# Kernel optimization log

Measured on AMD Instinct MI355X. Metric: run time of the kernel, lower is better.

Reference implementation:

```python
"""Hybrid bidirectional encoder trunk: DEPTH layers, each with four parallel token mixers
(differential attention, multi-head latent attention, GQA with 2-D axial rotary, dilated
sliding-window mixture) on one shared pre-RMSNorm input, merged by per-channel sigmoid gates,
then an output projection; a squared-ReLU MLP; and a gated per-layer input embedding.
The same weights are applied to two request groups.
Inputs : x_prompt (BATCH, SEQ, D_MODEL), x_sample (DEC_BATCH, DEC_SEQ, D_MODEL),
         p_prompt (DEPTH, BATCH, SEQ, 256), p_sample (DEPTH, DEC_BATCH, DEC_SEQ, 256), weights.
Outputs: (y_prompt (BATCH, SEQ, D_MODEL), y_sample (DEC_BATCH, DEC_SEQ, D_MODEL)).
"""
import math
import jax, jax.numpy as jnp
from jax import lax
import numpy as np

D_MODEL = 2048
BATCH = 1
SEQ = 8192
DEPTH = 2
DEC_BATCH = 16
DEC_SEQ = 2048

PLE_DIM = 256
GRID_W = 64
QBLK = 128
N_BRANCH = 4
H_A = 4
DK_A = 64
DV_A = 128
H_B = 4
Q_RANK_B = 512
KV_RANK_B = 512
DN_B = 128
DR_B = 64
DV_B = 128
H_C = 4
KV_C = 2
DH_C = 128
H_D = 4
DH_D = 128
DILATIONS = ((128, 1), (512, 4), (2048, 16))
N_DIL = 3
BRANCH_W = 512
D_FF = 4 * D_MODEL
N_BUCKETS = 32
REL_MAX_DIST = 1024
N_BIAS_HEADS = H_A + N_DIL * H_D
ROPE_THETA = 10000.0
NORM_EPS = 1e-6
NEG_INF = -1e30
IN_SIZES = (H_A * 2 * DK_A, H_A * 2 * DK_A, H_A * DV_A,
            Q_RANK_B, KV_RANK_B, DR_B,
            H_C * DH_C, KV_C * DH_C, KV_C * DH_C,
            N_DIL * H_D * DH_D, H_D * DH_D, H_D * DH_D)
IN_SPLITS = tuple(int(s) for s in np.cumsum(IN_SIZES)[:-1])
IN_WIDTH = int(sum(IN_SIZES))


def rms_norm(x, g):
    xf = x.astype(jnp.float32)
    y = xf * lax.rsqrt(jnp.mean(xf * xf, axis=-1, keepdims=True) + NORM_EPS)
    return (y * g).astype(x.dtype)


def rel_bucket(rel):
    half = N_BUCKETS // 2
    exact = half // 2
    n = jnp.abs(rel)
    nf = jnp.maximum(n, 1).astype(jnp.float32)
    large = exact + (jnp.log(nf / exact) / math.log(REL_MAX_DIST / exact) * (half - exact)).astype(jnp.int32)
    large = jnp.minimum(large, half - 1)
    return jnp.where(rel > 0, half, 0) + jnp.where(n < exact, n, large)


def rope(x, pos):
    d = x.shape[-1]
    half = d // 2
    inv = jnp.power(ROPE_THETA, -2.0 * jnp.arange(half, dtype=jnp.float32) / d)
    ang = pos[:, None] * inv[None, :]
    cos = jnp.cos(ang)[:, None, :]
    sin = jnp.sin(ang)[:, None, :]
    x1 = x[..., :half].astype(jnp.float32)
    x2 = x[..., half:].astype(jnp.float32)
    return jnp.concatenate([x1 * cos - x2 * sin, x2 * cos + x1 * sin], axis=-1).astype(x.dtype)


def axial_rope(x, row, col):
    half = x.shape[-1] // 2
    return jnp.concatenate([rope(x[..., :half], row), rope(x[..., half:], col)], axis=-1)


def dense_attention(q, k, v, bias_tbl, scale):
    B, S, Hk, G, dk = q.shape
    T = k.shape[1]
    nb = S // QBLK
    qb = q.reshape(B, nb, QBLK, Hk, G, dk).transpose(1, 0, 2, 3, 4, 5)
    kpos = jnp.arange(T, dtype=jnp.int32)

    def one(args):
        qblk, idx = args
        s = jnp.einsum('bqhgd,bkhd->bhgqk', qblk, k, preferred_element_type=jnp.float32) * scale
        if bias_tbl is not None:
            qpos = idx * QBLK + jnp.arange(QBLK, dtype=jnp.int32)
            bucket = rel_bucket(kpos[None, :] - qpos[:, None])
            s = s + bias_tbl[bucket].transpose(2, 3, 0, 1)
        p = jax.nn.softmax(s, axis=-1)
        return jnp.einsum('bhgqk,bkhd->bqhgd', p.astype(v.dtype), v)

    o = lax.map(one, (qb, jnp.arange(nb, dtype=jnp.int32)))
    return o.transpose(1, 0, 2, 3, 4, 5).reshape(B, S, Hk, G, v.shape[-1])


def dilated_band_attention(q, k, v, window, dil, bias_tbl, scale):
    B, S, H, d = q.shape
    half = window // (2 * dil)
    L = S // dil
    nb = -(-L // half)
    Lp = nb * half

    def to_sub(x):
        return x.reshape(B, L, dil, H, x.shape[-1]).transpose(0, 2, 1, 3, 4)

    qs = jnp.pad(to_sub(q), ((0, 0), (0, 0), (0, Lp - L), (0, 0), (0, 0))).reshape(B, dil, nb, half, H, d)

    def key_blocks(x):
        xp = jnp.pad(to_sub(x), ((0, 0), (0, 0), (half, Lp - L + half), (0, 0), (0, 0)))
        xb = xp.reshape(B, dil, nb + 2, half, H, x.shape[-1])
        return jnp.concatenate([xb[:, :, :-2], xb[:, :, 1:-1], xb[:, :, 2:]], axis=3)

    kb = key_blocks(k)
    vb = key_blocks(v)
    s = jnp.einsum('brnqhd,brnkhd->brnhqk', qs, kb, preferred_element_type=jnp.float32) * scale
    qi = jnp.arange(half, dtype=jnp.int32)[:, None]
    kj = jnp.arange(3 * half, dtype=jnp.int32)[None, :]
    rel = kj - half - qi
    bias = bias_tbl[rel_bucket(rel * dil)].transpose(2, 0, 1)
    kpos = (jnp.arange(nb, dtype=jnp.int32)[:, None] - 1) * half + kj
    valid = (kpos >= 0) & (kpos < L)
    mask = (jnp.abs(rel) <= half)[None] & valid[:, None, :]
    s = jnp.where(mask[:, None], s + bias, NEG_INF)
    lse = jax.nn.logsumexp(s, axis=-1)
    p = jnp.exp(s - lse[..., None])
    o = jnp.einsum('brnhqk,brnkhd->brnqhd', p.astype(v.dtype), vb)
    o = o.reshape(B, dil, Lp, H, d)[:, :, :L].transpose(0, 2, 1, 3, 4).reshape(B, S, H, d)
    lse = lse.transpose(0, 1, 2, 4, 3).reshape(B, dil, Lp, H)[:, :, :L].transpose(0, 2, 1, 3).reshape(B, S, H)
    return o, lse


def diff_attention(aq, ak, av, q_g, k_g, lq1, lk1, lq2, lk2, out_g, bias_tbl, lam_init):
    B, S, _ = aq.shape
    q = rms_norm(aq.reshape(B, S, H_A, 2, DK_A), q_g)
    k = rms_norm(ak.reshape(B, S, H_A, 2, DK_A), k_g)
    v = av.reshape(B, S, H_A, DV_A)
    tbl = bias_tbl[:, :, None]
    o1 = dense_attention(q[:, :, :, 0, None], k[:, :, :, 0], v, tbl, DK_A ** -0.5)
    o2 = dense_attention(q[:, :, :, 1, None], k[:, :, :, 1], v, tbl, DK_A ** -0.5)
    lam = (jnp.exp(jnp.sum(lq1.astype(jnp.float32) * lk1.astype(jnp.float32)))
           - jnp.exp(jnp.sum(lq2.astype(jnp.float32) * lk2.astype(jnp.float32))) + lam_init)
    o = (o1 - lam.astype(o1.dtype) * o2)[:, :, :, 0]
    o = rms_norm(o, out_g) * (1.0 - lam_init)
    return o.reshape(B, S, H_A * DV_A)


def latent_attention(cq, ckv, kr, cq_g, ckv_g, w_uq, w_ukv, q_g, k_g, pos):
    B, S, _ = cq.shape
    q = (rms_norm(cq, cq_g) @ w_uq).reshape(B, S, H_B, DN_B + DR_B)
    kv = (rms_norm(ckv, ckv_g) @ w_ukv).reshape(B, S, H_B, DN_B + DV_B)
    k_nope = kv[..., :DN_B]
    v = kv[..., DN_B:]
    k = jnp.concatenate([k_nope, jnp.broadcast_to(kr[:, :, None, :], (B, S, H_B, DR_B))], axis=-1)
    q = rms_norm(q, q_g)
    k = rms_norm(k, k_g)
    q = jnp.concatenate([q[..., :DN_B], rope(q[..., DN_B:], pos)], axis=-1)
    k = jnp.concatenate([k[..., :DN_B], rope(k[..., DN_B:], pos)], axis=-1)
    o = dense_attention(q[:, :, :, None], k, v, None, (DN_B + DR_B) ** -0.5)
    return o.reshape(B, S, H_B * DV_B)


def axial_gqa(cq, ck, cv, q_g, k_g, row, col):
    B, S, _ = cq.shape
    q = axial_rope(rms_norm(cq.reshape(B, S, H_C, DH_C), q_g), row, col)
    k = axial_rope(rms_norm(ck.reshape(B, S, KV_C, DH_C), k_g), row, col)
    v = cv.reshape(B, S, KV_C, DH_C)
    o = dense_attention(q.reshape(B, S, KV_C, H_C // KV_C, DH_C), k, v, None, DH_C ** -0.5)
    return o.reshape(B, S, H_C * DH_C)


def dilated_mixture(dq, dk, dv, q_g, k_g, bias_tbl):
    B, S, _ = dq.shape
    q = rms_norm(dq.reshape(B, S, N_DIL, H_D, DH_D), q_g)
    k = rms_norm(dk.reshape(B, S, H_D, DH_D), k_g)
    v = dv.reshape(B, S, H_D, DH_D)
    outs = []
    lses = []
    for g, (window, dil) in enumerate(DILATIONS):
        o, l = dilated_band_attention(q[:, :, g], k, v, window, dil,
                                      bias_tbl[:, g * H_D:(g + 1) * H_D], DH_D ** -0.5)
        outs.append(o)
        lses.append(l)
    w = jax.nn.softmax(jnp.stack(lses), axis=0)
    o = jnp.einsum('gbsh,gbshd->bshd', w.astype(v.dtype), jnp.stack(outs))
    return o.reshape(B, S, H_D * DH_D)


def setup_inputs(seed: int = 0) -> dict:
    key = jax.random.key(seed)
    ks = iter(jax.random.split(key, 40))
    f32 = jnp.float32

    def nrm(shape, scale):
        return jax.random.normal(next(ks), shape, f32) * scale

    def gain(shape):
        return 1.0 + 0.1 * jax.random.normal(next(ks), shape, f32)

    return {
        'x_prompt': nrm((BATCH, SEQ, D_MODEL), 1.0),
        'x_sample': nrm((DEC_BATCH, DEC_SEQ, D_MODEL), 1.0),
        'p_prompt': nrm((DEPTH, BATCH, SEQ, PLE_DIM), 1.0),
        'p_sample': nrm((DEPTH, DEC_BATCH, DEC_SEQ, PLE_DIM), 1.0),
        'rel_bias': nrm((N_BUCKETS, N_BIAS_HEADS), 0.5),
        'norm_mix': gain((DEPTH, D_MODEL)),
        'w_in': nrm((DEPTH, D_MODEL, IN_WIDTH), D_MODEL ** -0.5),
        'a_q_norm': gain((DEPTH, DK_A)),
        'a_k_norm': gain((DEPTH, DK_A)),
        'a_lambda_q1': nrm((DEPTH, DK_A), 0.1),
        'a_lambda_k1': nrm((DEPTH, DK_A), 0.1),
        'a_lambda_q2': nrm((DEPTH, DK_A), 0.1),
        'a_lambda_k2': nrm((DEPTH, DK_A), 0.1),
        'a_out_norm': gain((DEPTH, DV_A)),
        'b_cq_norm': gain((DEPTH, Q_RANK_B)),
        'b_ckv_norm': gain((DEPTH, KV_RANK_B)),
        'b_w_uq': nrm((DEPTH, Q_RANK_B, H_B * (DN_B + DR_B)), Q_RANK_B ** -0.5),
        'b_w_ukv': nrm((DEPTH, KV_RANK_B, H_B * (DN_B + DV_B)), KV_RANK_B ** -0.5),
        'b_q_norm': gain((DEPTH, DN_B + DR_B)),
        'b_k_norm': gain((DEPTH, DN_B + DR_B)),
        'c_q_norm': gain((DEPTH, DH_C)),
        'c_k_norm': gain((DEPTH, DH_C)),
        'd_q_norm': gain((DEPTH, DH_D)),
        'd_k_norm': gain((DEPTH, DH_D)),
        'w_gate': nrm((DEPTH, N_BRANCH, D_MODEL, D_MODEL), D_MODEL ** -0.5),
        'w_branch': nrm((DEPTH, N_BRANCH, BRANCH_W, D_MODEL), BRANCH_W ** -0.5),
        'w_out': nrm((DEPTH, D_MODEL, D_MODEL), D_MODEL ** -0.5),
        'norm_ffn': gain((DEPTH, D_MODEL)),
        'w_ff1': nrm((DEPTH, D_MODEL, D_FF), D_MODEL ** -0.5),
        'w_ff2': nrm((DEPTH, D_FF, D_MODEL), D_FF ** -0.5),
        'norm_ple': gain((DEPTH, D_MODEL)),
        'w_ple_gate': nrm((DEPTH, D_MODEL, D_MODEL), D_MODEL ** -0.5),
        'w_ple_proj': nrm((DEPTH, PLE_DIM, D_MODEL), PLE_DIM ** -0.5),
    }


def reference(x_prompt, x_sample, p_prompt, p_sample, rel_bias, norm_mix, w_in,
              a_q_norm, a_k_norm, a_lambda_q1, a_lambda_k1, a_lambda_q2, a_lambda_k2, a_out_norm,
              b_cq_norm, b_ckv_norm, b_w_uq, b_w_ukv, b_q_norm, b_k_norm,
              c_q_norm, c_k_norm, d_q_norm, d_k_norm,
              w_gate, w_branch, w_out, norm_ffn, w_ff1, w_ff2,
              norm_ple, w_ple_gate, w_ple_proj):
    bias_a = rel_bias[:, :H_A]
    bias_d = rel_bias[:, H_A:]

    def trunk(x, p):
        B, S, _ = x.shape
        rows = S // GRID_W
        pos = jnp.arange(S, dtype=jnp.float32)
        row = jnp.repeat(jnp.arange(rows, dtype=jnp.float32), GRID_W)
        col = jnp.tile(jnp.arange(GRID_W, dtype=jnp.float32), rows)
        for i in range(DEPTH):
            lam_init = 0.8 - 0.6 * math.exp(-0.3 * i)
            h = rms_norm(x, norm_mix[i])
            (aq, ak, av, bcq, bckv, bkr, cq, ck, cv, dq, dk, dv) = jnp.split(h @ w_in[i], IN_SPLITS, axis=-1)
            branches = (
                diff_attention(aq, ak, av, a_q_norm[i], a_k_norm[i], a_lambda_q1[i], a_lambda_k1[i],
                               a_lambda_q2[i], a_lambda_k2[i], a_out_norm[i], bias_a, lam_init),
                latent_attention(bcq, bckv, bkr, b_cq_norm[i], b_ckv_norm[i], b_w_uq[i], b_w_ukv[i],
                                 b_q_norm[i], b_k_norm[i], pos),
                axial_gqa(cq, ck, cv, c_q_norm[i], c_k_norm[i], row, col),
                dilated_mixture(dq, dk, dv, d_q_norm[i], d_k_norm[i], bias_d),
            )
            merged = jax.nn.sigmoid(h @ w_gate[i, 0]) * (branches[0] @ w_branch[i, 0])
            for b in range(1, N_BRANCH):
                merged = merged + jax.nn.sigmoid(h @ w_gate[i, b]) * (branches[b] @ w_branch[i, b])
            x = x + merged @ w_out[i]
            h2 = rms_norm(x, norm_ffn[i])
            x = x + jnp.square(jax.nn.relu(h2 @ w_ff1[i])) @ w_ff2[i]
            h3 = rms_norm(x, norm_ple[i])
            x = x + jax.nn.sigmoid(h3 @ w_ple_gate[i]) * (p[i] @ w_ple_proj[i])
        return x

    y_prompt = trunk(x_prompt, p_prompt)
    y_sample = trunk(x_sample, p_sample)
    return (y_prompt, y_sample)
```

## Files before the change

### kernel.hip

```cpp
#include <hip/hip_runtime.h>
#include <hip/hip_cooperative_groups.h>
#include <cstdio>
#include <cstdint>
namespace cg = cooperative_groups;

#ifndef COOP
#define COOP 1
#endif
#ifndef ATTN_V2
#define ATTN_V2 1
#endif

#define LAS __attribute__((address_space(3)))
typedef unsigned short bf16_t;
typedef short bf16x8 __attribute__((ext_vector_type(8)));
typedef float f32x4 __attribute__((ext_vector_type(4)));
typedef float f32x16 __attribute__((ext_vector_type(16)));
typedef unsigned u32x4 __attribute__((ext_vector_type(4)));
typedef unsigned u32x2 __attribute__((ext_vector_type(2)));
typedef float f32x4u __attribute__((ext_vector_type(4), aligned(4)));

constexpr int DM = 2048, TALL = 40960, TP = 8192, SS = 2048;
constexpr int NP = 5120;
constexpr int TCM = 24576;
constexpr int NVT = 1280;
constexpr int DFF = 8192;
constexpr int PC_AQ = 0, PC_AK = 512, PC_BCQ = 1024, PC_BCKV = 1536, PC_CQ = 2048, PC_CK = 2560, PC_DQ = 2816, PC_DK = 4352, PC_BKR = 4864;
constexpr float LOG2E = 1.4426950408889634f;
constexpr float EPS = 1e-6f;
constexpr int TABA_N = 16384, TABA_OFF = 8192, TABD_N = 2304, TABD_OFF = 1152;

constexpr size_t MiB = 1u << 20;
constexpr size_t WS_CTL = 0;
constexpr size_t WS_TABA = 64 * 1024;
constexpr size_t WS_TABD = 384 * 1024;
constexpr size_t WS_SS = 512 * 1024;
constexpr size_t WS_W = 1 * MiB;
constexpr size_t WO_IN = 0;
constexpr size_t WO_INV = WO_IN + (size_t)NP * 2048 * 2;
constexpr size_t WO_G = WO_INV + (size_t)NVT * 2048 * 2;
constexpr size_t WO_B = WO_G + (size_t)8192 * 2048 * 2;
constexpr size_t WO_O = WO_B + (size_t)8192 * 512 * 2;
constexpr size_t WO_1 = WO_O + (size_t)2048 * 2048 * 2;
constexpr size_t WO_2 = WO_1 + (size_t)8192 * 2048 * 2;
constexpr size_t WO_PG = WO_2 + (size_t)2048 * 8192 * 2;
constexpr size_t WO_PP = WO_PG + (size_t)2048 * 2048 * 2;
constexpr size_t WO_UQ = WO_PP + (size_t)2048 * 256 * 2;
constexpr size_t WO_UKN = WO_UQ + (size_t)768 * 512 * 2;
constexpr size_t WO_UKV = WO_UKN + (size_t)512 * 512 * 2;
constexpr size_t WO_END = WO_UKV + (size_t)512 * 512 * 2;
static_assert(WO_END <= 148 * MiB, "weights");
constexpr size_t WS_H = WS_W + 148 * MiB;
constexpr size_t WS_R1 = WS_H + (size_t)TCM * 2048 * 2;
constexpr size_t R1_PROJ = 0;
constexpr size_t R1_VT = R1_PROJ + (size_t)TCM * NP * 2;
constexpr size_t R1_QB = R1_VT + (size_t)NVT * TCM * 2;
constexpr size_t R1_KB = R1_QB + (size_t)TCM * 768 * 2;
constexpr size_t R1_VTB = R1_KB + (size_t)TCM * 768 * 2;
constexpr size_t R1_END = R1_VTB + (size_t)512 * TCM * 2;
static_assert(R1_END >= (size_t)TCM * 8192 * 2, "Y / FFH overlay");
constexpr size_t WS_R2 = WS_R1 + R1_END;
constexpr size_t WS_XB = WS_R2 + (size_t)TCM * 2048 * 4;
constexpr size_t WS_SSP = WS_XB + (size_t)TALL * 2048 * 2;
constexpr size_t WS_END = WS_SSP + 2 * (size_t)TCM * 32 * 4;

constexpr int LDS_BYTES = 147456;

typedef float f32x2_t __attribute__((ext_vector_type(2))); typedef __bf16 bf16x2_t __attribute__((ext_vector_type(2)));
__device__ __forceinline__ unsigned cvt_pk_bf16(float lo, float hi) { f32x2_t v = {lo, hi}; bf16x2_t b = __builtin_convertvector(v, bf16x2_t); return __builtin_bit_cast(unsigned, b); }
__device__ __forceinline__ float bf_lo(unsigned u) { return __uint_as_float(u << 16); }
__device__ __forceinline__ float bf_hi(unsigned u) { return __uint_as_float(u & 0xffff0000u); }
__device__ __forceinline__ float wave_sum(float v) {
#pragma unroll
    for (int o = 1; o < 64; o <<= 1) v += __shfl_xor(v, o);
    return v;
}
__device__ __forceinline__ float sigmoidf_fast(float x) { return __builtin_amdgcn_rcpf(1.0f + __builtin_amdgcn_exp2f(-x * LOG2E)); }
__device__ __forceinline__ const float* xrow_ptr(const float* s0, const float* s1, int m) { return m < TP ? s0 + (size_t)m * DM : s1 + (size_t)(m - TP) * DM; }

namespace pg8 {
constexpr int BM = 256, BK = 64, HALF = 128, HTB = HALF * BK * 2, STAGE_BYTES = 8 * HTB, NXCD = 8, WGM = 8;
__host__ __device__ __forceinline__ int lds_byte(int r, int c) { const int st = (r >> 4) * 2 + (c >> 5), rr = r & 15, cc = c & 31, ob = rr * 64 + cc * 2; return st * 1024 + (ob ^ (((ob >> 9) & 1) << 5)); }
__host__ __device__ __forceinline__ void stage_rc(int b, int& R, int& C) { const int st = b / 1024, sb = b % 1024, swz = sb ^ (((sb >> 9) & 1) << 5); R = (st >> 1) * 16 + swz / 64; C = (st & 1) * 32 + (swz % 64) / 2; }
__host__ __device__ __forceinline__ int perm32(int rho) { const int n = rho >> 4, i = rho & 15; return 8 * (i >> 2) + 4 * n + (i & 3); }

struct Unit { int pm, pn; long aoff; };
struct Gemm { const bf16_t* A; const bf16_t* Bt; int lda, ldb, K; };

struct Order {
    int nM, nN, nwg, G, c, rep, adiv; long astep;
    __device__ void init(int nM_, int nN_, int G_, int c_, int rep_, int adiv_, long astep_) { nM = nM_; nN = nN_; nwg = nM * nN; G = G_; c = c_; rep = rep_; adiv = adiv_; astep = astep_; }
    __device__ bool next(int i, Unit& u) const {
        const int t = i / rep, sub = i - t * rep;
        const long L = (long)t * G + c; if (L >= nwg) return false;
        int wgid = (int)L; { const int q = nwg / NXCD, r = nwg % NXCD, xcd = wgid % NXCD, off = wgid / NXCD; wgid = (xcd < r ? xcd * (q + 1) : r * (q + 1) + (xcd - r) * q) + off; }
        const int nig = WGM * nN, gid = wgid / nig, fm = gid * WGM, gsz = (nM - fm) < WGM ? (nM - fm) : WGM;
        u.pm = fm + ((wgid % nig) % gsz); const int pn = (wgid % nig) / gsz; u.pn = pn + sub * nN; u.aoff = (long)(pn / adiv) * astep; return true;
    }
};

__device__ __forceinline__ float row_rs(const float* p, int fq) {
    const f32x4 v0 = *(const f32x4*)(p + 8 * fq), v1 = *(const f32x4*)(p + 8 * fq + 4);
    float t = ((v0[0] + v0[1]) + (v0[2] + v0[3])) + ((v1[0] + v1[1]) + (v1[2] + v1[3]));
    t += __shfl_xor(t, 16); t += __shfl_xor(t, 32);
    return 1.0f / sqrtf(t * (1.0f / 2048.0f) + EPS);
}
enum { EK_BF16 = 0, EK_SPLIT192 = 1, EK_RELU2 = 2, EK_GATE = 3, EK_RES = 4, EK_PLE = 5 };
struct Epi {
    static constexpr bool PERM = true;
    int kind; bf16_t* O; long ldc; const bf16_t* Y;
    const bf16_t* xin; bf16_t* xob; float* xof; float* ssq; const float* rsq;
    __device__ __forceinline__ void operator()(const f32x4 (&acc)[2][2][4][2], const Unit& u, int wr, int wc, int fr, int fq) const {
        const int row0 = u.pm * BM + wr * 64 + fr, col0 = u.pn * BM + wc * 32 + 8 * fq;
        if (kind <= EK_RELU2) {
            float rsv[2][4];
#pragma unroll
            for (int ai = 0; ai < 2; ++ai)
#pragma unroll
                for (int m = 0; m < 4; ++m) rsv[ai][m] = (kind == EK_RELU2) ? row_rs(rsq + (size_t)(row0 + ai * HALF + m * 16) * 32, fq) : 1.f;
#pragma unroll
            for (int ai = 0; ai < 2; ++ai)
#pragma unroll
                for (int m = 0; m < 4; ++m) { const int row = row0 + ai * HALF + m * 16; const float rs = rsv[ai][m];
#pragma unroll
                    for (int bj = 0; bj < 2; ++bj) { int col = col0 + bj * HALF; f32x4 v0 = acc[ai][bj][m][0], v1 = acc[ai][bj][m][1];
                        if (kind == EK_RELU2) {
#pragma unroll
                            for (int e = 0; e < 4; ++e) { float a = fmaxf(v0[e], 0.f) * rs, b = fmaxf(v1[e], 0.f) * rs; v0[e] = a * a; v1[e] = b * b; } }
                        if (kind == EK_SPLIT192) col = (col >> 7) * 192 + (col & 127);
                        u32x4 w; w.x = cvt_pk_bf16(v0[0], v0[1]); w.y = cvt_pk_bf16(v0[2], v0[3]); w.z = cvt_pk_bf16(v1[0], v1[1]); w.w = cvt_pk_bf16(v1[2], v1[3]);
                        *(u32x4*)(O + (size_t)row * ldc + col) = w; } }
        } else if (kind == EK_GATE) {
            const int oc = u.pn * 64 + wc * 16 + 4 * fq;
#pragma unroll
            for (int ai = 0; ai < 2; ++ai) {
                u32x2 yv[4][4];
#pragma unroll
                for (int m = 0; m < 4; ++m) { const bf16_t* yp = Y + (size_t)(row0 + ai * HALF + m * 16) * 8192 + oc;
#pragma unroll
                    for (int b = 0; b < 4; ++b) yv[m][b] = *(const u32x2*)(yp + b * 2048); }
#pragma unroll
                for (int m = 0; m < 4; ++m) { const int row = row0 + ai * HALF + m * 16;
                    f32x4 r = (f32x4){0.f, 0.f, 0.f, 0.f};
#pragma unroll
                    for (int b = 0; b < 4; ++b) { const u32x2 y = yv[m][b]; const f32x4 v = acc[ai][b >> 1][m][b & 1];
                        r[0] += sigmoidf_fast(v[0]) * bf_lo(y.x); r[1] += sigmoidf_fast(v[1]) * bf_hi(y.x); r[2] += sigmoidf_fast(v[2]) * bf_lo(y.y); r[3] += sigmoidf_fast(v[3]) * bf_hi(y.y); }
                    u32x2 w; w.x = cvt_pk_bf16(r[0], r[1]); w.y = cvt_pk_bf16(r[2], r[3]);
                    *(u32x2*)(O + (size_t)row * 2048 + oc) = w; }
            }
        } else {
#pragma unroll
            for (int aq = 0; aq < 4; ++aq) { const int ai = aq >> 1, mb = (aq & 1) * 2;
                u32x4 xv[4][2], yv[4][2]; float rsv[4];
#pragma unroll
                for (int m = mb; m < mb + 2; ++m) { const int row = row0 + ai * HALF + m * 16;
                    rsv[m] = (kind == EK_PLE) ? row_rs(rsq + (size_t)row * 32, fq) : 1.f;
#pragma unroll
                    for (int bj = 0; bj < 2; ++bj) { const int col = col0 + bj * HALF; xv[m][bj] = *(const u32x4*)(xin + (size_t)row * DM + col);
                        if (kind == EK_PLE) yv[m][bj] = *(const u32x4*)(Y + (size_t)row * 2048 + col); } }
#pragma unroll
                for (int m = mb; m < mb + 2; ++m) { const int row = row0 + ai * HALF + m * 16; const float rs = rsv[m]; float sq = 0.f;
#pragma unroll
                    for (int bj = 0; bj < 2; ++bj) { const int col = col0 + bj * HALF; f32x4 v0 = acc[ai][bj][m][0], v1 = acc[ai][bj][m][1];
                        const u32x4 xb = xv[m][bj];
                        if (kind == EK_PLE) { const u32x4 y = yv[m][bj]; v0 = v0 * rs; v1 = v1 * rs;
                            v0[0] = sigmoidf_fast(v0[0]) * bf_lo(y.x); v0[1] = sigmoidf_fast(v0[1]) * bf_hi(y.x); v0[2] = sigmoidf_fast(v0[2]) * bf_lo(y.y); v0[3] = sigmoidf_fast(v0[3]) * bf_hi(y.y);
                            v1[0] = sigmoidf_fast(v1[0]) * bf_lo(y.z); v1[1] = sigmoidf_fast(v1[1]) * bf_hi(y.z); v1[2] = sigmoidf_fast(v1[2]) * bf_lo(y.w); v1[3] = sigmoidf_fast(v1[3]) * bf_hi(y.w); }
                        f32x4 n0, n1;
                        n0[0] = bf_lo(xb.x) + v0[0]; n0[1] = bf_hi(xb.x) + v0[1]; n0[2] = bf_lo(xb.y) + v0[2]; n0[3] = bf_hi(xb.y) + v0[3];
                        n1[0] = bf_lo(xb.z) + v1[0]; n1[1] = bf_hi(xb.z) + v1[1]; n1[2] = bf_lo(xb.w) + v1[2]; n1[3] = bf_hi(xb.w) + v1[3];
                        if (xof) { *(f32x4*)(xof + (size_t)row * DM + col) = n0; *(f32x4*)(xof + (size_t)row * DM + col + 4) = n1; }
                        else { u32x4 w; w.x = cvt_pk_bf16(n0[0], n0[1]); w.y = cvt_pk_bf16(n0[2], n0[3]); w.z = cvt_pk_bf16(n1[0], n1[1]); w.w = cvt_pk_bf16(n1[2], n1[3]);
                            *(u32x4*)(xob + (size_t)row * DM + col) = w; }
                        if (ssq) sq += (n0[0] * n0[0] + n0[1] * n0[1]) + (n0[2] * n0[2] + n0[3] * n0[3]) + (n1[0] * n1[0] + n1[1] * n1[1]) + (n1[2] * n1[2] + n1[3] * n1[3]); }
                    if (ssq) { sq += __shfl_xor(sq, 16); sq += __shfl_xor(sq, 32); if (fq == 0) ssq[(size_t)row * 32 + u.pn * 4 + wc] = sq; } }
            }
        }
    }
};

template <bool ALIGN_EPI = true>
__device__ __forceinline__ void gemm_phase(LAS unsigned char* lds, const Gemm g, const Order& S, const Epi& E, const int tid) {
    const int wid = __builtin_amdgcn_readfirstlane(tid >> 6), lane = tid & 63, wr = wid >> 2, wc = wid & 3, fr = lane & 15, fq = lane >> 4;
    const int K = g.K, nt = K / BK;
    unsigned voffA[2], voffB[2];
#pragma unroll
    for (int i = 0; i < 2; ++i) { int R, C; stage_rc(tid * 16 + i * 8192, R, C); const int Rb = Epi::PERM ? ((R & ~31) + perm32(R & 31)) : R;
        voffA[i] = (unsigned)(R * g.lda + C) * 2u; voffB[i] = (unsigned)(Rb * g.ldb + C) * 2u; }
    const size_t kstep = (size_t)(BK * 2);
    const size_t hstA = (size_t)HALF * g.lda * 2, hstB = (size_t)HALF * g.ldb * 2;
    const size_t tstA = 2 * hstA, tstB = 2 * hstB;
    const unsigned ldsw = (unsigned)wid * 1024u;
    const int aoff = lds_byte(wr * 64 + fr, fq * 8), boff = lds_byte(wc * 32 + fr, fq * 8);
#define PG8_SA(b, h) (((b) * 2 + (h)) * HTB)
#define PG8_SB(b, h) ((4 + (b) * 2 + (h)) * HTB)
#define PG8_STAGE(bufoff, gbase, voff) do { _Pragma("unroll") for (int _i = 0; _i < 2; ++_i) \
        __builtin_amdgcn_global_load_lds((const unsigned*)((const char*)(gbase) + (voff)[_i]), (LAS unsigned*)(lds + (bufoff) + ldsw + _i * 8192), 16, 0, 0); } while (0)
#define PG8_LDA(dst, b, h) do { _Pragma("unroll") for (int m = 0; m < 4; ++m) _Pragma("unroll") for (int k = 0; k < 2; ++k) dst[m][k] = *(const LAS bf16x8*)(lds + PG8_SA(b, h) + aoff + m * 2048 + k * 1024); } while (0)
#define PG8_LDB(dst, b, h) do { _Pragma("unroll") for (int n = 0; n < 2; ++n) _Pragma("unroll") for (int k = 0; k < 2; ++k) dst[n][k] = *(const LAS bf16x8*)(lds + PG8_SB(b, h) + boff + n * 2048 + k * 1024); } while (0)
#define PG8_MMA(ai, bj, At, Bt) do { __builtin_amdgcn_s_setprio(1); _Pragma("unroll") for (int m = 0; m < 4; ++m) _Pragma("unroll") for (int n = 0; n < 2; ++n) _Pragma("unroll") for (int k = 0; k < 2; ++k) \
        acc[ai][bj][m][n] = __builtin_amdgcn_mfma_f32_16x16x32_bf16(Bt[n][k], At[m][k], acc[ai][bj][m][n], 0, 0, 0); __builtin_amdgcn_s_setprio(0); } while (0)
#define PG8_WAIT_V(n) asm volatile("s_waitcnt vmcnt(" #n ")" ::: "memory")
#define PG8_WAIT_L(n) asm volatile("s_waitcnt lgkmcnt(" #n ")" ::: "memory")
#define PG8_BAR __builtin_amdgcn_s_barrier()
#define PG8_SCHED __builtin_amdgcn_sched_barrier(0)
    Unit cur, nxt; int ui = 0;
    if (!S.next(0, cur)) return;
    f32x4 acc[2][2][4][2];
#pragma unroll
    for (int a = 0; a < 2; ++a)
#pragma unroll
        for (int b = 0; b < 2; ++b)
#pragma unroll
            for (int m = 0; m < 4; ++m)
#pragma unroll
                for (int n = 0; n < 2; ++n) acc[a][b][m][n] = (f32x4){0.f, 0.f, 0.f, 0.f};
    bf16x8 At[4][2], B0[2][2], B1[2][2];
    const char* cA = (const char*)g.A + (size_t)cur.pm * tstA + cur.aoff; const char* cB = (const char*)g.Bt + (size_t)cur.pn * tstB;
    PG8_STAGE(PG8_SB(0, 0), cB, voffB); PG8_STAGE(PG8_SB(0, 1), cB + hstB, voffB); PG8_STAGE(PG8_SA(0, 0), cA, voffA); PG8_STAGE(PG8_SA(0, 1), cA + hstA, voffA);
    if (wr == 1) PG8_BAR;
    PG8_WAIT_V(2); PG8_BAR;
    PG8_STAGE(PG8_SB(1, 0), cB + kstep, voffB); PG8_STAGE(PG8_SA(1, 0), cA + kstep, voffA); PG8_STAGE(PG8_SB(1, 1), cB + hstB + kstep, voffB);
    PG8_WAIT_V(6); PG8_BAR;
    for (;;) {
        const bool has_next = S.next(ui + 1, nxt);
        const char* nA = has_next ? (const char*)g.A + (size_t)nxt.pm * tstA + nxt.aoff : cA; const char* nB = has_next ? (const char*)g.Bt + (size_t)nxt.pn * tstB : cB;
        for (int t = 0; t < nt; t += 2) {
            const bool last = (t == nt - 2);
            const char* a1 = cA + (size_t)(t + 1) * kstep;
            const char* a2 = last ? nA : cA + (size_t)(t + 2) * kstep; const char* b2 = last ? nB : cB + (size_t)(t + 2) * kstep;
            const char* a3 = a2 + kstep; const char* b3 = b2 + kstep;
            PG8_LDB(B0, 0, 0); PG8_LDB(B1, 0, 1); PG8_SCHED; PG8_LDA(At, 0, 0); PG8_STAGE(PG8_SA(1, 1), a1 + hstA, voffA);
            PG8_WAIT_V(8); PG8_WAIT_L(0); PG8_BAR; PG8_MMA(0, 0, At, B0); PG8_MMA(0, 1, At, B1); PG8_BAR; PG8_SCHED;
            PG8_LDA(At, 0, 1); PG8_STAGE(PG8_SB(0, 0), b2, voffB); PG8_STAGE(PG8_SB(0, 1), b2 + hstB, voffB); PG8_STAGE(PG8_SA(0, 0), a2, voffA);
            PG8_WAIT_V(8); PG8_WAIT_L(0); PG8_BAR; PG8_MMA(1, 0, At, B0); PG8_MMA(1, 1, At, B1); PG8_BAR; PG8_SCHED;
            PG8_LDB(B0, 1, 0); PG8_LDB(B1, 1, 1); PG8_SCHED; PG8_LDA(At, 1, 0); PG8_STAGE(PG8_SA(0, 1), a2 + hstA, voffA);
            PG8_WAIT_V(8); PG8_WAIT_L(0); PG8_BAR; PG8_MMA(0, 0, At, B0); PG8_MMA(0, 1, At, B1); PG8_BAR; PG8_SCHED;
            PG8_LDA(At, 1, 1); PG8_STAGE(PG8_SB(1, 0), b3, voffB); PG8_STAGE(PG8_SB(1, 1), b3 + hstB, voffB); PG8_STAGE(PG8_SA(1, 0), a3, voffA);
            PG8_WAIT_V(8); PG8_WAIT_L(0); PG8_BAR; PG8_MMA(1, 0, At, B0); PG8_MMA(1, 1, At, B1); PG8_BAR; PG8_SCHED;
        }
        if constexpr (ALIGN_EPI) { if (wr == 0) PG8_BAR; }
        E(acc, cur, wr, wc, fr, fq);
        if (!has_next) break;
#pragma unroll
        for (int a = 0; a < 2; ++a)
#pragma unroll
            for (int b = 0; b < 2; ++b)
#pragma unroll
                for (int m = 0; m < 4; ++m)
#pragma unroll
                    for (int n = 0; n < 2; ++n) acc[a][b][m][n] = (f32x4){0.f, 0.f, 0.f, 0.f};
        cur = nxt; cA = nA; cB = nB; ++ui;
        if constexpr (ALIGN_EPI) { if (wr == 1) PG8_BAR; }
    }
    PG8_WAIT_V(0);
    if constexpr (!ALIGN_EPI) { if (wr == 0) PG8_BAR; }
    PG8_BAR;
#undef PG8_SA
#undef PG8_SB
#undef PG8_STAGE
#undef PG8_LDA
#undef PG8_LDB
#undef PG8_MMA
#undef PG8_WAIT_V
#undef PG8_WAIT_L
#undef PG8_BAR
#undef PG8_SCHED
}
}

struct Args { const float* in[33]; float* out; unsigned char* ws; int ph_lo, ph_hi; };
enum { I_XP = 0, I_XS, I_PP, I_PS, I_RELB, I_NMIX, I_WIN, I_AQN, I_AKN, I_ALQ1, I_ALK1, I_ALQ2, I_ALK2, I_AON, I_BCQN, I_BCKVN, I_BWUQ, I_BWUKV, I_BQN, I_BKN,
       I_CQN, I_CKN, I_DQN, I_DKN, I_WG, I_WB, I_WO, I_NFFN, I_W1, I_W2, I_NPLE, I_WPG, I_WPP };

__device__ __forceinline__ int rel_bucket(int rel) {
    const int n = rel < 0 ? -rel : rel;
    const float nf = (float)(n > 1 ? n : 1);
    int large = 8 + (int)(logf(nf / 8.0f) / 4.852030263919617f * 8.0f);
    large = large < 15 ? large : 15;
    return (rel > 0 ? 16 : 0) + (n < 8 ? n : large);
}
__device__ __forceinline__ void build_tables(const float* relb, float* tabA, float* tabD, int gtid, int gthreads) {
    for (int i = gtid; i < 4 * TABA_N; i += gthreads) { const int h = i / TABA_N, d = i % TABA_N - TABA_OFF; tabA[i] = relb[rel_bucket(d) * 16 + h] * LOG2E; }
    for (int i = gtid; i < 12 * TABD_N; i += gthreads) { const int gh = i / TABD_N, d = i % TABD_N - TABD_OFF; const int g = gh >> 2; const int dil = g == 0 ? 1 : (g == 1 ? 4 : 16);
        const int ad = d < 0 ? -d : d; const bool ok = (ad % dil == 0) && (ad <= 64 * dil);
        tabD[i] = ok ? relb[rel_bucket(d) * 16 + 4 + gh] * LOG2E : -1e30f; }
}
__device__ __forceinline__ void transpose_item(const float* W, int N, int k0, int n0, bf16_t* dst, int K, LAS float* scr, int lane, int gate_b = -1, const float* gsc = nullptr) {
#pragma unroll 8
    for (int i = 0; i < 32; ++i) { const int kk = 2 * i + (lane >> 5); float w = W[(size_t)(k0 + kk) * N + n0 + (lane & 31)]; if (gsc) w *= gsc[k0 + kk]; scr[kk * 33 + (lane & 31)] = w; }
    asm volatile("s_waitcnt lgkmcnt(0)" ::: "memory");
    const int c = lane & 7;
#pragma unroll
    for (int j = 0; j < 4; ++j) { const int n = (lane >> 3) + 8 * j; const LAS float* s = scr + (8 * c) * 33 + n;
        u32x4 o; o.x = cvt_pk_bf16(s[0 * 33], s[1 * 33]); o.y = cvt_pk_bf16(s[2 * 33], s[3 * 33]); o.z = cvt_pk_bf16(s[4 * 33], s[5 * 33]); o.w = cvt_pk_bf16(s[6 * 33], s[7 * 33]);
        size_t drow = (size_t)n;
        if (gate_b >= 0) { const int nn = n0 + n, j = nn & 63; drow = (size_t)((nn >> 6) * 256 + 128 * (gate_b >> 1) + 32 * (j >> 4) + 8 * ((j >> 2) & 3) + 4 * (gate_b & 1) + (j & 3)); }
        *(u32x4*)(dst + drow * K + k0 + 8 * c) = o; }
    asm volatile("s_waitcnt lgkmcnt(0)" ::: "memory");
}
__device__ __forceinline__ int win_row(int n0) {
    if (n0 < 512) return PC_AQ + n0;
    if (n0 < 1024) return PC_AK + (n0 - 512);
    if (n0 < 1536) return -(0 + (n0 - 1024) + 1);
    if (n0 < 2048) return PC_BCQ + (n0 - 1536);
    if (n0 < 2560) return PC_BCKV + (n0 - 2048);
    if (n0 < 2624) return PC_BKR + (n0 - 2560);
    if (n0 < 3136) return PC_CQ + (n0 - 2624);
    if (n0 < 3392) return PC_CK + (n0 - 3136);
    if (n0 < 3648) return -(512 + (n0 - 3392) + 1);
    if (n0 < 5184) return PC_DQ + (n0 - 3648);
    if (n0 < 5696) return PC_DK + (n0 - 5184);
    return -(768 + (n0 - 5696) + 1);
}
__device__ __forceinline__ void convert_weights(const Args& a, int layer, unsigned char* W, LAS float* scr, int gw, int ngw, int lane) {
    constexpr int I_IN = 32 * 194, I_G = 4 * 32 * 64, I_B = 4 * 8 * 64, I_O = 32 * 64, I_1 = 32 * 256, I_2 = 128 * 64, I_PG = 32 * 64, I_PPn = 4 * 64, I_UQ = 8 * 24, I_UKV = 8 * 32;
    constexpr int NIT = I_IN + I_G + I_B + I_O + I_1 + I_2 + I_PG + I_PPn + I_UQ + I_UKV;
    for (int it = gw; it < NIT; it += ngw) {
        int r = it;
        if (r < I_IN) { const int kb = r / 194, nb = r % 194; const int dr = win_row(nb * 32);
            bf16_t* dst = dr >= 0 ? (bf16_t*)(W + WO_IN) + (size_t)dr * 2048 : (bf16_t*)(W + WO_INV) + (size_t)(-dr - 1) * 2048;
            transpose_item(a.in[I_WIN] + (size_t)layer * 2048 * 6208, 6208, kb * 64, nb * 32, dst, 2048, scr, lane); continue; } r -= I_IN;
        if (r < I_G) { const int b = r / 2048, q = r % 2048, kb = q / 64, nb = q % 64;
            transpose_item(a.in[I_WG] + ((size_t)layer * 4 + b) * 2048 * 2048, 2048, kb * 64, nb * 32, (bf16_t*)(W + WO_G), 2048, scr, lane, b); continue; } r -= I_G;
        if (r < I_B) { const int b = r / 512, q = r % 512, kb = q / 64, nb = q % 64;
            transpose_item(a.in[I_WB] + ((size_t)layer * 4 + b) * 512 * 2048, 2048, kb * 64, nb * 32, (bf16_t*)(W + WO_B) + ((size_t)b * 2048 + nb * 32) * 512, 512, scr, lane); continue; } r -= I_B;
        if (r < I_O) { const int kb = r / 64, nb = r % 64;
            transpose_item(a.in[I_WO] + (size_t)layer * 2048 * 2048, 2048, kb * 64, nb * 32, (bf16_t*)(W + WO_O) + (size_t)(nb * 32) * 2048, 2048, scr, lane); continue; } r -= I_O;
        if (r < I_1) { const int kb = r / 256, nb = r % 256;
            transpose_item(a.in[I_W1] + (size_t)layer * 2048 * 8192, 8192, kb * 64, nb * 32, (bf16_t*)(W + WO_1) + (size_t)(nb * 32) * 2048, 2048, scr, lane, -1, a.in[I_NFFN] + layer * DM); continue; } r -= I_1;
        if (r < I_2) { const int kb = r / 64, nb = r % 64;
            transpose_item(a.in[I_W2] + (size_t)layer * 8192 * 2048, 2048, kb * 64, nb * 32, (bf16_t*)(W + WO_2) + (size_t)(nb * 32) * 8192, 8192, scr, lane); continue; } r -= I_2;
        if (r < I_PG) { const int kb = r / 64, nb = r % 64;
            transpose_item(a.in[I_WPG] + (size_t)layer * 2048 * 2048, 2048, kb * 64, nb * 32, (bf16_t*)(W + WO_PG) + (size_t)(nb * 32) * 2048, 2048, scr, lane, -1, a.in[I_NPLE] + layer * DM); continue; } r -= I_PG;
        if (r < I_PPn) { const int kb = r / 64, nb = r % 64;
            transpose_item(a.in[I_WPP] + (size_t)layer * 256 * 2048, 2048, kb * 64, nb * 32, (bf16_t*)(W + WO_PP) + (size_t)(nb * 32) * 256, 256, scr, lane); continue; } r -= I_PPn;
        if (r < I_UQ) { const int kb = r / 24, nb = r % 24;
            transpose_item(a.in[I_BWUQ] + (size_t)layer * 512 * 768, 768, kb * 64, nb * 32, (bf16_t*)(W + WO_UQ) + (size_t)(nb * 32) * 512, 512, scr, lane); continue; } r -= I_UQ;
        { const int kb = r / 32, nb = r % 32; const int n0 = nb * 32, h = n0 >> 8, j0 = n0 & 255;
            bf16_t* dst = j0 < 128 ? (bf16_t*)(W + WO_UKN) + (size_t)(h * 128 + j0) * 512 : (bf16_t*)(W + WO_UKV) + (size_t)(h * 128 + j0 - 128) * 512;
            transpose_item(a.in[I_BWUKV] + (size_t)layer * 512 * 1024, 1024, kb * 64, n0, dst, 512, scr, lane); }
    }
}

__device__ __forceinline__ void norm_row_bf(const bf16_t* x, const float* g, bf16_t* out, int lane) {
    f32x4 v[8]; float s = 0.f;
#pragma unroll
    for (int j = 0; j < 8; ++j) { const u32x2 u = *(const u32x2*)(x + 4 * lane + 256 * j); v[j][0] = bf_lo(u.x); v[j][1] = bf_hi(u.x); v[j][2] = bf_lo(u.y); v[j][3] = bf_hi(u.y);
        s += (v[j][0] * v[j][0] + v[j][1] * v[j][1]) + (v[j][2] * v[j][2] + v[j][3] * v[j][3]); }
    const float rs = 1.0f / sqrtf(wave_sum(s) * (1.0f / 2048.0f) + EPS);
#pragma unroll
    for (int j = 0; j < 8; ++j) { const f32x4 gg = *(const f32x4*)(g + 4 * lane + 256 * j);
        u32x2 w; w.x = cvt_pk_bf16(v[j][0] * rs * gg[0], v[j][1] * rs * gg[1]); w.y = cvt_pk_bf16(v[j][2] * rs * gg[2], v[j][3] * rs * gg[3]);
        *(u32x2*)(out + 4 * lane + 256 * j) = w; }
}
__device__ __forceinline__ void norm_row(const float* x, const float* g, bf16_t* out, int lane, bf16_t* xb) {
    f32x4 v[8]; float s = 0.f;
#pragma unroll
    for (int j = 0; j < 8; ++j) { v[j] = *(const f32x4*)(x + 4 * lane + 256 * j); s += (v[j][0] * v[j][0] + v[j][1] * v[j][1]) + (v[j][2] * v[j][2] + v[j][3] * v[j][3]);
        u32x2 w; w.x = cvt_pk_bf16(v[j][0], v[j][1]); w.y = cvt_pk_bf16(v[j][2], v[j][3]); *(u32x2*)(xb + 4 * lane + 256 * j) = w; }
    const float rs = 1.0f / sqrtf(wave_sum(s) * (1.0f / 2048.0f) + EPS);
#pragma unroll
    for (int j = 0; j < 8; ++j) { const f32x4 gg = *(const f32x4*)(g + 4 * lane + 256 * j);
        u32x2 w; w.x = cvt_pk_bf16(v[j][0] * rs * gg[0], v[j][1] * rs * gg[1]); w.y = cvt_pk_bf16(v[j][2] * rs * gg[2], v[j][3] * rs * gg[3]);
        *(u32x2*)(out + 4 * lane + 256 * j) = w; }
}
__device__ __forceinline__ void load8(const bf16_t* p, float (&f)[8]) { const u32x4 v = *(const u32x4*)p; f[0] = bf_lo(v.x); f[1] = bf_hi(v.x); f[2] = bf_lo(v.y); f[3] = bf_hi(v.y); f[4] = bf_lo(v.z); f[5] = bf_hi(v.z); f[6] = bf_lo(v.w); f[7] = bf_hi(v.w); }
__device__ __forceinline__ void store8(bf16_t* p, const float (&f)[8]) { u32x4 w; w.x = cvt_pk_bf16(f[0], f[1]); w.y = cvt_pk_bf16(f[2], f[3]); w.z = cvt_pk_bf16(f[4], f[5]); w.w = cvt_pk_bf16(f[6], f[7]); *(u32x4*)p = w; }
template <int GRP> __device__ __forceinline__ void norm8(float (&f)[8], const float* g, float scale, int lane) {
    float s = 0.f;
#pragma unroll
    for (int e = 0; e < 8; ++e) s += f[e] * f[e];
#pragma unroll
    for (int o = 1; o < GRP; o <<= 1) s += __shfl_xor(s, o);
    const float rs = scale / sqrtf(s * (1.0f / (GRP * 8)) + EPS);
    const int gi = (lane & (GRP - 1)) * 8;
#pragma unroll
    for (int e = 0; e < 8; ++e) f[e] = f[e] * rs * g[gi + e];
}
__device__ __forceinline__ float rope_inv(int i) { return __builtin_amdgcn_exp2f(-(float)i * (13.287712379549449f / 32.0f)) * 0.15915494309189535f; }
__device__ __forceinline__ void sincos_rev(float rev, float& sn, float& cs) { rev -= rintf(rev); sn = __builtin_amdgcn_sinf(rev); cs = __builtin_amdgcn_cosf(rev); }
__device__ __forceinline__ void axial_rope8(float (&f)[8], float rowpos, float colpos, int lane) {
    const int j = lane & 15, hf = j >> 3, jj = j & 7; const float pos = hf ? colpos : rowpos; const float sgn = jj < 4 ? -1.f : 1.f; const int i0 = 8 * (jj & 3);
#pragma unroll
    for (int e = 0; e < 8; ++e) { const float pv = __shfl_xor(f[e], 4); float sn, cs; sincos_rev(pos * rope_inv(i0 + e), sn, cs); f[e] = f[e] * cs + sgn * pv * sn; }
}
__device__ __forceinline__ void post1_row(const Args& a, int layer, bf16_t* P, int tseq, int lane) {
    float f[8];
    const float sA = 0.125f * LOG2E, sC = 0.08838834764831845f * LOG2E;
    load8(P + PC_AQ + 8 * lane, f); norm8<8>(f, a.in[I_AQN] + layer * 64, sA, lane); store8(P + PC_AQ + 8 * lane, f);
    load8(P + PC_AK + 8 * lane, f); norm8<8>(f, a.in[I_AKN] + layer * 64, 1.f, lane); store8(P + PC_AK + 8 * lane, f);
    load8(P + PC_BCQ + 8 * lane, f); norm8<64>(f, a.in[I_BCQN] + layer * 512, 1.f, lane); store8(P + PC_BCQ + 8 * lane, f);
    load8(P + PC_BCKV + 8 * lane, f); norm8<64>(f, a.in[I_BCKVN] + layer * 512, 1.f, lane); store8(P + PC_BCKV + 8 * lane, f);
    const float rowpos = (float)(tseq >> 6), colpos = (float)(tseq & 63);
    load8(P + PC_CQ + 8 * lane, f); norm8<16>(f, a.in[I_CQN] + layer * 128, sC, lane); axial_rope8(f, rowpos, colpos, lane); store8(P + PC_CQ + 8 * lane, f);
    { const int l2 = lane & 31; load8(P + PC_CK + 8 * l2, f); norm8<16>(f, a.in[I_CKN] + layer * 128, 1.f, lane); axial_rope8(f, rowpos, colpos, lane); if (lane < 32) store8(P + PC_CK + 8 * l2, f); }
#pragma unroll
    for (int p = 0; p < 3; ++p) { load8(P + PC_DQ + 512 * p + 8 * lane, f); norm8<16>(f, a.in[I_DQN] + layer * 128, sC, lane); store8(P + PC_DQ + 512 * p + 8 * lane, f); }
    load8(P + PC_DK + 8 * lane, f); norm8<16>(f, a.in[I_DKN] + layer * 128, 1.f, lane); store8(P + PC_DK + 8 * lane, f);
}
__device__ __forceinline__ void mla_norm_rope(float (&f)[8], float (&r)[4], const float* g, float scale, float pos, int lane) {
    const int j = lane & 15;
    float s = 0.f;
#pragma unroll
    for (int e = 0; e < 8; ++e) s += f[e] * f[e];
#pragma unroll
    for (int e = 0; e < 4; ++e) s += r[e] * r[e];
#pragma unroll
    for (int o = 1; o < 16; o <<= 1) s += __shfl_xor(s, o);
    const float rs = scale / sqrtf(s * (1.0f / 192.0f) + EPS);
#pragma unroll
    for (int e = 0; e < 8; ++e) f[e] = f[e] * rs * g[8 * j + e];
#pragma unroll
    for (int e = 0; e < 4; ++e) r[e] = r[e] * rs * g[128 + 4 * j + e];
    const float sgn = j < 8 ? -1.f : 1.f; const int i0 = 4 * (j & 7);
#pragma unroll
    for (int e = 0; e < 4; ++e) { const float pv = __shfl_xor(r[e], 8); float sn, cs; sincos_rev(pos * rope_inv(i0 + e), sn, cs); r[e] = r[e] * cs + sgn * pv * sn; }
}
__device__ __forceinline__ void post2_row(const Args& a, int layer, bf16_t* Q, bf16_t* Kr, const bf16_t* P, int tseq, int lane) {
    const int h = lane >> 4, j = lane & 15; const float pos = (float)tseq;
    float f[8], r[4];
    { bf16_t* q = Q + h * 192; load8(q + 8 * j, f); const u32x2 v = *(const u32x2*)(q + 128 + 4 * j); r[0] = bf_lo(v.x); r[1] = bf_hi(v.x); r[2] = bf_lo(v.y); r[3] = bf_hi(v.y);
      mla_norm_rope(f, r, a.in[I_BQN] + layer * 192, 0.07216878364870323f * LOG2E, pos, lane);
      store8(q + 8 * j, f); u32x2 w; w.x = cvt_pk_bf16(r[0], r[1]); w.y = cvt_pk_bf16(r[2], r[3]); *(u32x2*)(q + 128 + 4 * j) = w; }
    { bf16_t* k = Kr + h * 192; load8(k + 8 * j, f); const u32x2 v = *(const u32x2*)(P + PC_BKR + 4 * j); r[0] = bf_lo(v.x); r[1] = bf_hi(v.x); r[2] = bf_lo(v.y); r[3] = bf_hi(v.y);
      mla_norm_rope(f, r, a.in[I_BKN] + layer * 192, 1.f, pos, lane);
      store8(k + 8 * j, f); u32x2 w; w.x = cvt_pk_bf16(r[0], r[1]); w.y = cvt_pk_bf16(r[2], r[3]); *(u32x2*)(k + 128 + 4 * j) = w; }
}

struct AState { float m, l; f32x16 o[4]; };
__device__ __forceinline__ void astate_init(AState& st) { st.m = -3.0e38f; st.l = 0.f;
#pragma unroll
    for (int d = 0; d < 4; ++d)
#pragma unroll
        for (int r = 0; r < 16; ++r) st.o[d][r] = 0.f; }
template <int DK, bool TAB, bool QLDS = false>
__device__ __forceinline__ void attn_pass(AState& st, const bf16_t* qp, const bf16_t* kp, long ldk, const bf16_t* vp, long ldv, int kbeg, int kend, const float* tp, LAS bf16x8* qst = nullptr) {
    constexpr int NS = DK / 16;
    bf16x8 qf[QLDS ? 1 : NS], kf[NS];
    if (QLDS) {
#pragma unroll
        for (int s = 0; s < NS; ++s) qst[s * 64] = *(const bf16x8*)(qp + 16 * s);
    } else {
#pragma unroll
        for (int s = 0; s < NS; ++s) qf[s] = *(const bf16x8*)(qp + 16 * s);
    }
    { const bf16_t* k0p = kp + (long)kbeg * ldk;
#pragma unroll
      for (int s = 0; s < NS; ++s) kf[s] = *(const bf16x8*)(k0p + 16 * s); }
    for (int k0 = kbeg; k0 < kend; k0 += 32) {
        bf16x8 vf[4][2];
#pragma unroll
        for (int d = 0; d < 4; ++d)
#pragma unroll
            for (int s = 0; s < 2; ++s) vf[d][s] = *(const bf16x8*)(vp + (long)(32 * d) * ldv + k0 + 16 * s);
        f32x4 tb[4];
        if (TAB) {
#pragma unroll
            for (int s = 0; s < 2; ++s) { tb[2 * s] = *(const f32x4u*)(tp + k0 + 16 * s); tb[2 * s + 1] = *(const f32x4u*)(tp + k0 + 16 * s + 4); } }
        f32x16 sc;
#pragma unroll
        for (int r = 0; r < 16; ++r) sc[r] = 0.f;
#pragma unroll
        for (int s = 0; s < NS; ++s) sc = __builtin_amdgcn_mfma_f32_32x32x16_bf16(kf[s], QLDS ? qst[s * 64] : qf[QLDS ? 0 : s], sc, 0, 0, 0);
        if (k0 + 32 < kend) { const bf16_t* knp = kp + (long)(k0 + 32) * ldk;
#pragma unroll
            for (int s = 0; s < NS; ++s) kf[s] = *(const bf16x8*)(knp + 16 * s); }
        if (TAB) {
#pragma unroll
            for (int r = 0; r < 16; ++r) sc[r] += tb[r >> 2][r & 3]; }
        float mx = sc[0];
#pragma unroll
        for (int r = 1; r < 16; ++r) mx = fmaxf(mx, sc[r]);
        mx = fmaxf(mx, __shfl_xor(mx, 32));
        const float mn = fmaxf(st.m, mx);
        const float alpha = __builtin_amdgcn_exp2f(st.m - mn);
        st.m = mn;
        float ps = 0.f;
#pragma unroll
        for (int r = 0; r < 16; ++r) { sc[r] = __builtin_amdgcn_exp2f(sc[r] - mn); ps += sc[r]; }
        st.l = st.l * alpha + ps;
#pragma unroll
        for (int d = 0; d < 4; ++d)
#pragma unroll
            for (int r = 0; r < 16; ++r) st.o[d][r] *= alpha;
        u32x4 p0, p1;
        p0.x = cvt_pk_bf16(sc[0], sc[1]); p0.y = cvt_pk_bf16(sc[2], sc[3]); p0.z = cvt_pk_bf16(sc[4], sc[5]); p0.w = cvt_pk_bf16(sc[6], sc[7]);
        p1.x = cvt_pk_bf16(sc[8], sc[9]); p1.y = cvt_pk_bf16(sc[10], sc[11]); p1.z = cvt_pk_bf16(sc[12], sc[13]); p1.w = cvt_pk_bf16(sc[14], sc[15]);
        const bf16x8 pf0 = __builtin_bit_cast(bf16x8, p0), pf1 = __builtin_bit_cast(bf16x8, p1);
#pragma unroll
        for (int d = 0; d < 4; ++d) { st.o[d] = __builtin_amdgcn_mfma_f32_32x32x16_bf16(vf[d][0], pf0, st.o[d], 0, 0, 0); st.o[d] = __builtin_amdgcn_mfma_f32_32x32x16_bf16(vf[d][1], pf1, st.o[d], 0, 0, 0); }
    }
}
__device__ __forceinline__ void astate_finish(AState& st) {
    const float l = st.l + __shfl_xor(st.l, 32); const float inv = 1.0f / l;
#pragma unroll
    for (int d = 0; d < 4; ++d)
#pragma unroll
        for (int r = 0; r < 16; ++r) st.o[d][r] *= inv;
}
__device__ __forceinline__ void store_o(const f32x16 (&o)[4], bf16_t* op) {
#pragma unroll
    for (int d = 0; d < 4; ++d)
#pragma unroll
        for (int g = 0; g < 4; ++g) { u32x2 w; w.x = cvt_pk_bf16(o[d][4 * g], o[d][4 * g + 1]); w.y = cvt_pk_bf16(o[d][4 * g + 2], o[d][4 * g + 3]); *(u32x2*)(op + 32 * d + 8 * g) = w; }
}
__device__ __forceinline__ int pi32(int n) { return (n & ~12) | ((n & 4) << 1) | ((n & 8) >> 1); }

struct AttnBufs { const bf16_t* PROJ; const bf16_t* VT; const bf16_t* QB; const bf16_t* KB; const bf16_t* VTB; bf16_t* BR; const float* tabA; const float* tabD; };

__device__ __forceinline__ void attn_unit(const Args& a, const AttnBufs& B, int layer, int mixer, int head, int row0  , int S, int q0  , int lane, LAS float* stash) {
#define ATT_LANE_SETUP int ln_ = lane; asm volatile("" : "+v"(ln_)); const int n = ln_ & 31, hi = ln_ >> 5, pr = pi32(n); const long qrow = (long)row0 + q0 + n; bf16_t* op = B.BR + qrow * 2048 + 4 * hi;
#ifdef ONLY_MIXER
    mixer = ONLY_MIXER;
#endif
    if (mixer == 0) {
        ATT_LANE_SETUP
        const float lam_init = layer == 0 ? 0.2f : 0.35550906759f;
        const float d1 = wave_sum(a.in[I_ALQ1][layer * 64 + lane] * a.in[I_ALK1][layer * 64 + lane]);
        const float d2 = wave_sum(a.in[I_ALQ2][layer * 64 + lane] * a.in[I_ALK2][layer * 64 + lane]);
        const float lam = expf(d1) - expf(d2) + lam_init;
        const bf16_t* vp = B.VT + (long)(head * 128 + n) * TCM + row0 + 8 * hi;
        const float* tp = B.tabA + head * TABA_N + TABA_OFF - (q0 + n) + 8 * hi;
        { AState st; astate_init(st);
          attn_pass<64, true>(st, B.PROJ + qrow * NP + PC_AQ + head * 128 + 8 * hi, B.PROJ + (long)(row0 + pr) * NP + PC_AK + head * 128 + 8 * hi, NP, vp, TCM, 0, S, tp);
          astate_finish(st);
#pragma unroll
          for (int d = 0; d < 4; ++d)
#pragma unroll
              for (int r = 0; r < 16; ++r) stash[(d * 16 + r) * 64 + lane] = st.o[d][r]; }
        AState st; astate_init(st);
        attn_pass<64, true>(st, B.PROJ + qrow * NP + PC_AQ + head * 128 + 64 + 8 * hi, B.PROJ + (long)(row0 + pr) * NP + PC_AK + head * 128 + 64 + 8 * hi, NP, vp, TCM, 0, S, tp);
        astate_finish(st);
        float ss = 0.f;
#pragma unroll
        for (int d = 0; d < 4; ++d)
#pragma unroll
            for (int r = 0; r < 16; ++r) { const float v = stash[(d * 16 + r) * 64 + lane] - lam * st.o[d][r]; st.o[d][r] = v; ss += v * v; }
        ss += __shfl_xor(ss, 32);
        const float rs = (1.0f - lam_init) / sqrtf(ss * (1.0f / 128.0f) + EPS);
        const float* gn = a.in[I_AON] + layer * 128 + 4 * hi;
#pragma unroll
        for (int d = 0; d < 4; ++d)
#pragma unroll
            for (int g = 0; g < 4; ++g) { const f32x4 gg = *(const f32x4*)(gn + 32 * d + 8 * g);
#pragma unroll
                for (int e = 0; e < 4; ++e) st.o[d][4 * g + e] *= rs * gg[e]; }
        store_o(st.o, op + head * 128);
    } else if (mixer == 1) {
        ATT_LANE_SETUP
        AState st; astate_init(st);
        attn_pass<192, false, true>(st, B.QB + qrow * 768 + head * 192 + 8 * hi, B.KB + (long)(row0 + pr) * 768 + head * 192 + 8 * hi, 768,
                              B.VTB + (long)(head * 128 + n) * TCM + row0 + 8 * hi, TCM, 0, S, nullptr, (LAS bf16x8*)stash + lane);
        astate_finish(st); store_o(st.o, op + 512 + head * 128);
    } else if (mixer == 2) {
        ATT_LANE_SETUP
        const int kv = head >> 1;
        AState st; astate_init(st);
        attn_pass<128, false>(st, B.PROJ + qrow * NP + PC_CQ + head * 128 + 8 * hi, B.PROJ + (long)(row0 + pr) * NP + PC_CK + kv * 128 + 8 * hi, NP,
                              B.VT + (long)(512 + kv * 128 + n) * TCM + row0 + 8 * hi, TCM, 0, S, nullptr);
        astate_finish(st); store_o(st.o, op + 1024 + head * 128);
    } else {
        ATT_LANE_SETUP
        AState st; astate_init(st);
        const bf16_t* kp = B.PROJ + (long)(row0 + pr) * NP + PC_DK + head * 128 + 8 * hi;
        const bf16_t* vp = B.VT + (long)(768 + head * 128 + n) * TCM + row0 + 8 * hi;
#pragma unroll 1
        for (int g = 0; g < 3; ++g) { const int W = g == 0 ? 64 : (g == 1 ? 256 : 1024);
            const int kb = q0 - W > 0 ? q0 - W : 0, ke = q0 + 32 + W < S ? q0 + 32 + W : S;
            attn_pass<128, true>(st, B.PROJ + qrow * NP + PC_DQ + (g * 4 + head) * 128 + 8 * hi, kp, NP, vp, TCM, kb, ke, B.tabD + (g * 4 + head) * TABD_N + TABD_OFF - (q0 + n) + 8 * hi); }
        astate_finish(st); store_o(st.o, op + 1536 + head * 128);
    }
}
__device__ __forceinline__ void attn_phase(const Args& a, const AttnBufs& B, int layer, int chunk, unsigned* ctr, int lane, LAS float* stash) {
    const int npr = chunk == 0 ? 1 : 0, nsm = chunk == 0 ? 4 : 12, TC = chunk == 0 ? 16384 : 24576;
    const int nP = npr * 1024, nS = nsm * 256, nD = TC / 8, total = 3 * nP + 3 * nS + nD;
    for (;;) {
        unsigned uu = 0; if (lane == 0) uu = atomicAdd(ctr, 1u);
        int u = __builtin_amdgcn_readfirstlane((int)uu);
        if (u >= total) break;
        int mixer, head, row0, S, q0;
        if (u < 3 * nP) { mixer = u / nP; const int r = u % nP; q0 = (r % 256) * 32; head = r / 256; row0 = 0; S = TP; }
        else { u -= 3 * nP;
            if (u < 3 * nS) { mixer = u / nS; const int r = u % nS; q0 = (r % 64) * 32; head = (r / 64) % 4; row0 = npr * TP + (r / 256) * SS; S = SS; }
            else { u -= 3 * nS; mixer = 3; const int qb = u % (TC / 32); head = u / (TC / 32); const int q = qb * 32;
                if (npr && q < TP) { row0 = 0; S = TP; } else { row0 = npr * TP + ((q - npr * TP) / SS) * SS; S = SS; }
                q0 = q - row0; } }
#ifdef ONLY_MIXER
        if (mixer != ONLY_MIXER) continue;
#endif
        attn_unit(a, B, layer, mixer, head, row0, S, q0, lane, stash);
    }
}


constexpr int A2_RSV = 144, A2_BUFSZ = 64 * 400 + 128 * A2_RSV;
static_assert(2 * A2_BUFSZ <= 131072 && 2 * A2_BUFSZ >= 65536, "attention LDS");

template <int NS, int RSK, bool USETAB>
__device__ __forceinline__ void a2_tile(AState& st, LAS unsigned char* bb, int kfo, int vfo, const bf16x8 (&qf)[NS], const float* tpk, float iv) {
#define A2_SB() __builtin_amdgcn_sched_barrier(0x0124)
    f32x4 tb[8];
    if (USETAB) {
#pragma unroll
        for (int s = 0; s < 4; ++s) { tb[2 * s] = *(const f32x4u*)(tpk + 16 * s); tb[2 * s + 1] = *(const f32x4u*)(tpk + 16 * s + 4); } }
    f32x16 ini, sc0, sc1;
#pragma unroll
    for (int r = 0; r < 16; ++r) ini[r] = iv;
    u32x4 pw[4];
    float mx = -3.0e38f, ps = 0.f;
#pragma unroll
    for (int s = 0; s < NS; ++s) { const bf16x8 kf0 = *(const LAS bf16x8*)(bb + kfo + 32 * s); sc0 = __builtin_amdgcn_mfma_f32_32x32x16_bf16(kf0, qf[s], s == 0 ? ini : sc0, 0, 0, 0); }
    A2_SB();
#pragma unroll
    for (int s = 0; s < NS; ++s) {
        const bf16x8 kf1 = *(const LAS bf16x8*)(bb + kfo + 32 * RSK + 32 * s);
        sc1 = __builtin_amdgcn_mfma_f32_32x32x16_bf16(kf1, qf[s], s == 0 ? ini : sc1, 0, 0, 0);
        A2_SB();
#pragma unroll
        for (int pp = (8 * s) / NS; pp < (8 * (s + 1)) / NS; ++pp) {
            float x0 = sc0[2 * pp], x1 = sc0[2 * pp + 1];
            if (USETAB) { x0 += tb[(2 * pp) >> 2][(2 * pp) & 3]; x1 += tb[(2 * pp + 1) >> 2][(2 * pp + 1) & 3]; }
            mx = fmaxf(mx, fmaxf(x0, x1));
            const float e0 = __builtin_amdgcn_exp2f(x0), e1 = __builtin_amdgcn_exp2f(x1);
            ps += e0 + e1; pw[pp >> 2][pp & 3] = cvt_pk_bf16(e0, e1); }
        A2_SB();
    }
    {
        const bf16x8 pf0 = __builtin_bit_cast(bf16x8, pw[0]), pf1 = __builtin_bit_cast(bf16x8, pw[1]);
#pragma unroll
        for (int i = 0; i < 8; ++i) { const int h = i >> 2, d = i & 3;
            const bf16x8 v = *(const LAS bf16x8*)(bb + vfo + (32 * d) * A2_RSV + 32 * h);
            st.o[d] = __builtin_amdgcn_mfma_f32_32x32x16_bf16(v, h ? pf1 : pf0, st.o[d], 0, 0, 0);
            A2_SB();
            { const int pp = i; float x0 = sc1[2 * pp], x1 = sc1[2 * pp + 1];
              if (USETAB) { x0 += tb[4 + ((2 * pp) >> 2)][(2 * pp) & 3]; x1 += tb[4 + ((2 * pp + 1) >> 2)][(2 * pp + 1) & 3]; }
              mx = fmaxf(mx, fmaxf(x0, x1));
              const float e0 = __builtin_amdgcn_exp2f(x0), e1 = __builtin_amdgcn_exp2f(x1);
              ps += e0 + e1; pw[2 + (pp >> 2)][pp & 3] = cvt_pk_bf16(e0, e1); }
            A2_SB(); }
    }
    {
        const bf16x8 pf2 = __builtin_bit_cast(bf16x8, pw[2]), pf3 = __builtin_bit_cast(bf16x8, pw[3]);
#pragma unroll
        for (int i = 0; i < 8; ++i) { const int h = i >> 2, d = i & 3;
            const bf16x8 v = *(const LAS bf16x8*)(bb + vfo + (32 * d) * A2_RSV + 64 + 32 * h);
            st.o[d] = __builtin_amdgcn_mfma_f32_32x32x16_bf16(v, h ? pf3 : pf2, st.o[d], 0, 0, 0); }
    }
    st.l += ps;
    mx = fmaxf(mx, __shfl_xor(mx, 32));
    if (__any(mx > 8.0f)) {
        const float dm = fmaxf(mx, 0.f); const float alpha = __builtin_amdgcn_exp2f(-dm); st.m += dm; st.l *= alpha;
#pragma unroll
        for (int d = 0; d < 4; ++d)
#pragma unroll
            for (int r = 0; r < 16; ++r) st.o[d][r] *= alpha;
    }
#undef A2_SB
}
template <int DKL, int DK, bool TAB, bool FARC = false>
__device__ __forceinline__ void attn2_pass(AState& st, LAS unsigned char* buf, const bf16_t* qp, int koff, const bf16_t* Kg, long ldk, const bf16_t* Vg, long ldv,
                                           int kbeg, int kend, const float* tp, int wlo, int whi, int tid_in, int lane, int qw = 0, float cneg = 0.f, float cpos = 0.f) {
    constexpr int NS = DK / 16, PR = DKL / 8, NKP = DKL / 64, RSK = DKL * 2 + 16, KBYTES = 64 * RSK;
    int tid = tid_in; asm volatile("" : "+v"(tid));
    const int n = lane & 31, hi = lane >> 5, pr = pi32(n);
    bf16x8 qf[NS];
#pragma unroll
    for (int s = 0; s < NS; ++s) qf[s] = *(const bf16x8*)(qp + 16 * s);
    u32x4 kreg[NKP], vreg[2];
    int krow[NKP], kc[NKP];
#pragma unroll
    for (int i = 0; i < NKP; ++i) { const int p = tid + 512 * i; krow[i] = p / PR; kc[i] = p % PR; }
#define A2_GLOAD(k0_) do { _Pragma("unroll") for (int i = 0; i < NKP; ++i) kreg[i] = *(const u32x4*)(Kg + (long)((k0_) + krow[i]) * ldk + 8 * kc[i]); \
        _Pragma("unroll") for (int i = 0; i < 2; ++i) { const int p = tid + 512 * i; vreg[i] = *(const u32x4*)(Vg + (long)(p >> 3) * ldv + (k0_) + 8 * (p & 7)); } } while (0)
#define A2_LSTORE(b_) do { _Pragma("unroll") for (int i = 0; i < NKP; ++i) *(LAS u32x4*)(buf + (b_) * A2_BUFSZ + krow[i] * RSK + kc[i] * 16) = kreg[i]; \
        _Pragma("unroll") for (int i = 0; i < 2; ++i) { const int p = tid + 512 * i; *(LAS u32x4*)(buf + (b_) * A2_BUFSZ + KBYTES + (p >> 3) * A2_RSV + (p & 7) * 16) = vreg[i]; } } while (0)
    A2_GLOAD(kbeg); A2_LSTORE(0); __syncthreads();
    int b = 0;
    const int kfo = pr * RSK + koff + hi * 16, vfo = KBYTES + n * A2_RSV + hi * 16;
    if (st.m < -1.0e38f) {
        f32x16 sc;
#pragma unroll
        for (int r = 0; r < 16; ++r) sc[r] = 0.f;
#pragma unroll
        for (int s = 0; s < NS; ++s) { const bf16x8 kf0 = *(const LAS bf16x8*)(buf + kfo + 32 * s); sc = __builtin_amdgcn_mfma_f32_32x32x16_bf16(kf0, qf[s], sc, 0, 0, 0); }
        float mx = sc[0];
#pragma unroll
        for (int r = 1; r < 16; ++r) mx = fmaxf(mx, sc[r]);
        mx = fmaxf(mx, __shfl_xor(mx, 32));
        st.m = fmaxf(mx, -60.0f);
    }
    for (int k0 = kbeg; k0 < kend; k0 += 64) {
        const bool more = k0 + 64 < kend;
        if (more) A2_GLOAD(k0 + 64);
        LAS unsigned char* bb = buf + b * A2_BUFSZ;
        if (!(k0 + 64 <= wlo || k0 >= whi)) {
            float iv = -st.m; bool usetab = TAB;
            if (FARC) { if (k0 + 63 - qw <= -576) { iv += cneg; usetab = false; } else if (k0 - qw - 31 >= 576) { iv += cpos; usetab = false; } }
            if (TAB && usetab) a2_tile<NS, RSK, true>(st, bb, kfo, vfo, qf, tp + k0, iv);
            else a2_tile<NS, RSK, false>(st, bb, kfo, vfo, qf, tp, iv);
        }
        if (more) A2_LSTORE(b ^ 1);
        __syncthreads();
        b ^= 1;
    }
#undef A2_GLOAD
#undef A2_LSTORE
}

__device__ __forceinline__ void attn2_unit(const Args& a, const AttnBufs& B, int layer, int mixer, int head, int row0, int S, int q0, int tid, int lane, int wave, LAS unsigned char* buf) {
#ifdef ONLY_MIXER2
    mixer = ONLY_MIXER2;
#endif
    if (mixer == 0) {
        int ln_ = lane; asm volatile("" : "+v"(ln_)); const int n = ln_ & 31, hi = ln_ >> 5;
        const int half = wave >> 2, qw = q0 + 32 * (wave & 3); const long qrow = (long)row0 + qw + n;
        const float lam_init = layer == 0 ? 0.2f : 0.35550906759f;
        AState st; astate_init(st);
        attn2_pass<128, 64, true, true>(st, buf, B.PROJ + qrow * NP + PC_AQ + head * 128 + 64 * half + 8 * hi, 128 * half, B.PROJ + (long)row0 * NP + PC_AK + head * 128, NP,
                                  B.VT + (long)(head * 128) * TCM + row0, TCM, 0, S, B.tabA + head * TABA_N + TABA_OFF - (qw + n) + 8 * hi, 0, S, tid, ln_,
                                  qw, B.tabA[head * TABA_N + TABA_OFF - 700], B.tabA[head * TABA_N + TABA_OFF + 700]);
        astate_finish(st);
        LAS float* xb = (LAS float*)buf + (wave & 3) * 4096;
        if (half == 1) {
#pragma unroll
            for (int d = 0; d < 4; ++d)
#pragma unroll
                for (int r = 0; r < 16; ++r) xb[(d * 16 + r) * 64 + ln_] = st.o[d][r]; }
        __syncthreads();
        if (half == 0) {
            const float d1 = wave_sum(a.in[I_ALQ1][layer * 64 + ln_] * a.in[I_ALK1][layer * 64 + ln_]);
            const float d2 = wave_sum(a.in[I_ALQ2][layer * 64 + ln_] * a.in[I_ALK2][layer * 64 + ln_]);
            const float lam = expf(d1) - expf(d2) + lam_init;
            float ss = 0.f;
#pragma unroll
            for (int d = 0; d < 4; ++d)
#pragma unroll
                for (int r = 0; r < 16; ++r) { const float v = st.o[d][r] - lam * xb[(d * 16 + r) * 64 + ln_]; st.o[d][r] = v; ss += v * v; }
            ss += __shfl_xor(ss, 32);
            const float rs = (1.0f - lam_init) / sqrtf(ss * (1.0f / 128.0f) + EPS);
            const float* gn = a.in[I_AON] + layer * 128 + 4 * hi;
#pragma unroll
            for (int d = 0; d < 4; ++d)
#pragma unroll
                for (int g = 0; g < 4; ++g) { const f32x4 gg = *(const f32x4*)(gn + 32 * d + 8 * g);
#pragma unroll
                    for (int e = 0; e < 4; ++e) st.o[d][4 * g + e] *= rs * gg[e]; }
            store_o(st.o, B.BR + qrow * 2048 + 4 * hi + head * 128);
        }
    } else if (mixer == 1) {
        int ln_ = lane; asm volatile("" : "+v"(ln_)); const int n = ln_ & 31, hi = ln_ >> 5;
        const int qw = q0 + 32 * wave; const long qrow = (long)row0 + qw + n;
        AState st; astate_init(st);
        attn2_pass<192, 192, false>(st, buf, B.QB + qrow * 768 + head * 192 + 8 * hi, 0, B.KB + (long)row0 * 768 + head * 192, 768,
                                    B.VTB + (long)(head * 128) * TCM + row0, TCM, 0, S, nullptr, 0, S, tid, ln_);
        astate_finish(st); store_o(st.o, B.BR + qrow * 2048 + 4 * hi + 512 + head * 128);
    } else if (mixer == 2) {
        int ln_ = lane; asm volatile("" : "+v"(ln_)); const int n = ln_ & 31, hi = ln_ >> 5;
        const int qw = q0 + 32 * wave; const long qrow = (long)row0 + qw + n; const int kv = head >> 1;
        AState st; astate_init(st);
        attn2_pass<128, 128, false>(st, buf, B.PROJ + qrow * NP + PC_CQ + head * 128 + 8 * hi, 0, B.PROJ + (long)row0 * NP + PC_CK + kv * 128, NP,
                                    B.VT + (long)(512 + kv * 128) * TCM + row0, TCM, 0, S, nullptr, 0, S, tid, ln_);
        astate_finish(st); store_o(st.o, B.BR + qrow * 2048 + 4 * hi + 1024 + head * 128);
    } else {
        int ln_ = lane; asm volatile("" : "+v"(ln_)); const int n = ln_ & 31, hi = ln_ >> 5;
        const int qw = q0 + 32 * wave; const long qrow = (long)row0 + qw + n;
        AState st; astate_init(st);
#pragma unroll 1
        for (int g = 0; g < 3; ++g) { const int W = g == 0 ? 64 : (g == 1 ? 256 : 1024);
            const int kb = q0 - W > 0 ? q0 - W : 0, ke = q0 + 256 + W < S ? q0 + 256 + W : S;
            attn2_pass<128, 128, true>(st, buf, B.PROJ + qrow * NP + PC_DQ + (g * 4 + head) * 128 + 8 * hi, 0, B.PROJ + (long)row0 * NP + PC_DK + head * 128, NP,
                                       B.VT + (long)(768 + head * 128) * TCM + row0, TCM, kb, ke, B.tabD + (g * 4 + head) * TABD_N + TABD_OFF - (qw + n) + 8 * hi, qw - W, qw + 32 + W, tid, ln_); }
        astate_finish(st); store_o(st.o, B.BR + qrow * 2048 + 4 * hi + 1536 + head * 128);
    }
}
__device__ __forceinline__ void attn2_phase(const Args& a, const AttnBufs& B, int layer, int chunk, unsigned* ctr, int tid, int lane, int wave, LAS unsigned char* lds) {
    const int npr = chunk == 0 ? 1 : 0, nsm = chunk == 0 ? 4 : 12, TC = chunk == 0 ? 16384 : 24576;
    const int c0 = npr * 128, c1 = npr * 128, c2 = npr * 256, c3 = TC / 64, c4 = nsm * 32, c5 = nsm * 32, c6 = nsm * 64;
    const int total = c0 + c1 + c2 + c3 + c4 + c5 + c6;
    volatile LAS int* uw = (volatile LAS int*)(lds + 131072);
    for (;;) {
        __syncthreads();
        if (tid == 0) *uw = (int)atomicAdd(ctr, 1u);
        __syncthreads();
        int u = __builtin_amdgcn_readfirstlane(*uw);
        if (u >= total) break;
        int mixer, head, row0, S, q0;
        if (u < c0 + c1 + c2) { row0 = 0; S = TP;
            if (u < c0) { mixer = 1; q0 = (u % 32) * 256; head = u / 32; }
            else if (u < c0 + c1) { u -= c0; mixer = 2; q0 = (u % 32) * 256; head = u / 32; }
            else { u -= c0 + c1; mixer = 0; q0 = (u % 64) * 128; head = u / 64; }
        } else { u -= c0 + c1 + c2;
            if (u < c3) { mixer = 3; const int nb = TC / 256; const int q = (u % nb) * 256; head = u / nb;
                if (npr && q < TP) { row0 = 0; S = TP; } else { row0 = npr * TP + ((q - npr * TP) / SS) * SS; S = SS; }
                q0 = q - row0; }
            else { u -= c3; S = SS;
                if (u < c4) { mixer = 1; q0 = (u % 8) * 256; head = (u / 8) % 4; row0 = npr * TP + (u / 32) * SS; }
                else if (u < c4 + c5) { u -= c4; mixer = 2; q0 = (u % 8) * 256; head = (u / 8) % 4; row0 = npr * TP + (u / 32) * SS; }
                else { u -= c4 + c5; mixer = 0; q0 = (u % 16) * 128; head = (u / 16) % 4; row0 = npr * TP + (u / 64) * SS; } } }
        attn2_unit(a, B, layer, mixer, head, row0, S, q0, tid, lane, wave, lds);
    }
}


#define XB_TMO      128
#define XB_XCNT(j)  (256  + 64 * (j))
#define XB_XSUB(j)  (1280 + 64 * (j))
#define XB_XGEN(j)  (2304 + 64 * (j))
#define XB_TOP      3328
#define XB_TOPGEN   3392
#define XCD_BAR_WORDS 3456
#define XB_SPIN_CAP (1u << 22)
__device__ __forceinline__ unsigned xb_ld(unsigned* p)              { return __hip_atomic_load(p, __ATOMIC_RELAXED, __HIP_MEMORY_SCOPE_AGENT); }
__device__ __forceinline__ unsigned xb_add(unsigned* p, unsigned v) { return __hip_atomic_fetch_add(p, v, __ATOMIC_RELAXED, __HIP_MEMORY_SCOPE_AGENT); }
__device__ __forceinline__ unsigned xb_xcc_id() { return (unsigned)__builtin_amdgcn_s_getreg((3 << 11) | 20) & 0xFu; }
#define XB_SPIN(cond, bar) do { unsigned _sp = 0; while (cond) { __builtin_amdgcn_s_sleep(1); \
    if ((++_sp & 255u) == 0u) { if (xb_ld(&(bar)[XB_TMO])) break; if (_sp > XB_SPIN_CAP) { atomicAdd(&(bar)[XB_TMO], 1u); break; } } } } while (0)
struct XcdBarrier { unsigned* bar; unsigned x; volatile LAS unsigned* st; };
__device__ __forceinline__ XcdBarrier xcd_barrier_post(unsigned* bar, volatile LAS unsigned* st) {
    XcdBarrier b; b.bar = bar; b.x = xb_xcc_id(); b.st = st;
    if (threadIdx.x == 0) (void)xb_add(&bar[XB_XCNT(b.x)], 1u);
    return b;
}
__device__ __forceinline__ void xcd_barrier_complete(unsigned* bar, unsigned x, unsigned& nloc, unsigned& nx) {
    const unsigned G = gridDim.x * gridDim.y * gridDim.z;
    unsigned sum, cnt, mine, sp = 0u;
    for (;;) {
        sum = 0u; cnt = 0u; mine = 0u;
#pragma unroll
        for (unsigned j = 0; j < 16; ++j) { const unsigned c = xb_ld(&bar[XB_XCNT(j)]); sum += c; cnt += (c > 0u) ? 1u : 0u; mine = (j == x) ? c : mine; }
        if (sum == G) break;
        __builtin_amdgcn_s_sleep(1);
        if ((++sp & 255u) == 0u) { if (xb_ld(&bar[XB_TMO])) break; if (sp > XB_SPIN_CAP) { atomicAdd(&bar[XB_TMO], 1u); break; } }
    }
    nloc = mine > 0u ? mine : 1u; nx = cnt > 0u ? cnt : 1u;
}
__device__ __forceinline__ void xcd_barrier(const XcdBarrier& b) {
    asm volatile("s_waitcnt vmcnt(0)" ::: "memory");
    __syncthreads();
    if (threadIdx.x == 0) {
        unsigned* bar = b.bar;
        __builtin_amdgcn_s_waitcnt(0);
        unsigned nloc = b.st[0], nx = b.st[1];
        if (nloc == 0u) { xcd_barrier_complete(bar, b.x, nloc, nx); b.st[0] = nloc; b.st[1] = nx; }
        const unsigned old = xb_add(&bar[XB_XSUB(b.x)], 1u);
        const unsigned gen = old / nloc;
        if (old + 1u == (gen + 1u) * nloc) {
            __builtin_amdgcn_fence(__ATOMIC_RELEASE, "agent");
            asm volatile("s_waitcnt vmcnt(0)" ::: "memory");
            const unsigned og = xb_add(&bar[XB_TOP], 1u);
            const unsigned tg = og / nx;
            if (og + 1u == (tg + 1u) * nx) xb_add(&bar[XB_TOPGEN], 1u);
            else XB_SPIN(xb_ld(&bar[XB_TOPGEN]) == tg, bar);
            __builtin_amdgcn_fence(__ATOMIC_ACQUIRE, "agent");
            xb_add(&bar[XB_XGEN(b.x)], 1u);
            asm volatile("s_waitcnt vmcnt(0)" ::: "memory");
        } else {
            XB_SPIN(xb_ld(&bar[XB_XGEN(b.x)]) == gen, bar);
            __builtin_amdgcn_fence(__ATOMIC_ACQUIRE, "agent");
            asm volatile("s_waitcnt vmcnt(0)" ::: "memory");
        }
    }
    __syncthreads();
}

__global__ void __launch_bounds__(512, 2) mega(Args a) {
    extern __shared__ __attribute__((aligned(16))) unsigned char lds_raw[];
    LAS unsigned char* lds = (LAS unsigned char*)lds_raw;
    const int G = gridDim.x, bx = blockIdx.x;
    unsigned char* ws = a.ws;
    unsigned* ctl = (unsigned*)(ws + WS_CTL);
    float* tabA = (float*)(ws + WS_TABA); float* tabD = (float*)(ws + WS_TABD);
    unsigned char* W = ws + WS_W;
    bf16_t* H = (bf16_t*)(ws + WS_H);
    bf16_t* PROJ = (bf16_t*)(ws + WS_R1 + R1_PROJ); bf16_t* VT = (bf16_t*)(ws + WS_R1 + R1_VT); bf16_t* QB = (bf16_t*)(ws + WS_R1 + R1_QB);
    bf16_t* KB = (bf16_t*)(ws + WS_R1 + R1_KB); bf16_t* VTB = (bf16_t*)(ws + WS_R1 + R1_VTB);
    bf16_t* Y = (bf16_t*)(ws + WS_R1); bf16_t* FFH = (bf16_t*)(ws + WS_R1);
    bf16_t* BR = (bf16_t*)(ws + WS_R2); float* PART = (float*)(ws + WS_R2); bf16_t* U = (bf16_t*)(ws + WS_R2);
    bf16_t* MERGED = (bf16_t*)(ws + WS_R2); bf16_t* P16 = (bf16_t*)(ws + WS_R2 + 100 * MiB); bf16_t* XB = (bf16_t*)(ws + WS_XB);
    float* ssA = (float*)(ws + WS_SSP); float* ssB = ssA + (size_t)TCM * 32;
    cg::grid_group grid = cg::this_grid();
    volatile LAS unsigned* bst = (volatile LAS unsigned*)(lds + 131072 + 64);
    if (threadIdx.x < 2) bst[threadIdx.x] = 0u;
    __syncthreads();
    XcdBarrier xbar = xcd_barrier_post(ctl + 1024, bst);

    for (int pid = a.ph_lo; pid < a.ph_hi; ++pid) {
        int tid = threadIdx.x; asm volatile("" : "+v"(tid));
        const int lane = tid & 63, wave = __builtin_amdgcn_readfirstlane(tid >> 6);
        const int gw = bx * 8 + wave, ngw = G * 8;
        const int layer = pid / 25, q = pid % 25;
        if (q == 0) {
            if (layer == 0) build_tables(a.in[I_RELB], tabA, tabD, bx * 512 + tid, G * 512);
#ifndef NO_CONV
            convert_weights(a, layer, W, (LAS float*)(lds + wave * 16384), gw, ngw, lane);
#endif
        } else {
            const int chunk = (q - 1) / 12, kidx = (q - 1) % 12; const int k = kidx < 9 ? kidx + 1 : (kidx == 9 ? 11 : (kidx == 10 ? 12 : 15));
            const int m0 = chunk == 0 ? 0 : 16384, TC = chunk == 0 ? 16384 : 24576, nMt = TC / 256;
#ifdef NO_ROWS
            if (0) {
#else
            if (k == 1) {
#endif
                const float* g = a.in[I_NMIX] + layer * DM;
                for (int r = gw; r < TC; r += ngw) { const int m = m0 + r;
                    if (layer == 0) norm_row(xrow_ptr(a.in[I_XP], a.in[I_XS], m), g, H + (size_t)r * DM, lane, XB + (size_t)m * DM);
                    else norm_row_bf(XB + (size_t)m * DM, g, H + (size_t)r * DM, lane);
                    const float* pr = m < TP ? a.in[I_PP] + ((size_t)layer * TP + m) * 256 : a.in[I_PS] + ((size_t)layer * 32768 + (m - TP)) * 256;
                    const f32x4 v = *(const f32x4*)(pr + 4 * lane); u32x2 w; w.x = cvt_pk_bf16(v[0], v[1]); w.y = cvt_pk_bf16(v[2], v[3]); *(u32x2*)(P16 + (size_t)r * 256 + 4 * lane) = w;
                }
#ifdef NO_ROWS
            } else if (0) {
#else
            } else if (k == 3 || k == 5) {
#endif
                for (int r = gw; r < TC; r += ngw) { const int m = m0 + r; const int tseq = m < TP ? m : (m - TP) % SS;
                    if (k == 3) post1_row(a, layer, PROJ + (size_t)r * NP, tseq, lane);
                    else post2_row(a, layer, QB + (size_t)r * 768, KB + (size_t)r * 768, PROJ + (size_t)r * NP, tseq, lane); }
            } else if (k == 6) {
                AttnBufs B{PROJ, VT, QB, KB, VTB, BR, tabA, tabD};
#ifndef NO_ATTN
                #if ATTN_V2
                attn2_phase(a, B, layer, chunk, ctl + 64 * (layer * 2 + chunk), tid, lane, wave, lds);
#else
                attn_phase(a, B, layer, chunk, ctl + 64 * (layer * 2 + chunk), lane, (LAS float*)(lds + wave * 16384));
#endif
#endif
            } else {
                const int njobs = (k == 2 || k == 11) ? 2 : (k == 4 ? 3 : 1);
                int coff = 0;
                for (int j = 0; j < njobs; ++j) {
                    pg8::Gemm g; pg8::Epi E; int nM = nMt, nN = 8, rep = 1, adiv = 1 << 30; long astep = 0;
                    E.kind = pg8::EK_BF16; E.O = nullptr; E.ldc = 0; E.Y = nullptr; E.xin = nullptr; E.xob = nullptr; E.xof = nullptr; E.ssq = nullptr; E.rsq = nullptr;
                    bf16_t* XBc = XB + (size_t)m0 * DM;
                    g.A = H; g.Bt = (const bf16_t*)(W + WO_IN); g.lda = 2048; g.ldb = 2048; g.K = 2048;
                    if (k == 2 && j == 0) { nN = NP / 256; E.O = PROJ; E.ldc = NP; }
                    else if (k == 2) { g.A = (const bf16_t*)(W + WO_INV); g.Bt = H; nM = NVT / 256; nN = nMt; E.O = VT; E.ldc = TCM; }
                    else if (k == 4 && j == 0) { g.A = PROJ + PC_BCQ; g.lda = NP; g.Bt = (const bf16_t*)(W + WO_UQ); g.ldb = 512; g.K = 512; nN = 3; E.O = QB; E.ldc = 768; }
                    else if (k == 4 && j == 1) { g.A = PROJ + PC_BCKV; g.lda = NP; g.Bt = (const bf16_t*)(W + WO_UKN); g.ldb = 512; g.K = 512; nN = 2; E.kind = pg8::EK_SPLIT192; E.O = KB; E.ldc = 768; }
                    else if (k == 4) { g.A = (const bf16_t*)(W + WO_UKV); g.lda = 512; g.Bt = PROJ + PC_BCKV; g.ldb = NP; g.K = 512; nM = 2; nN = nMt; E.O = VTB; E.ldc = TCM; }
                    else if (k == 7) { g.A = BR; g.Bt = (const bf16_t*)(W + WO_B); g.ldb = 512; g.K = 512; nN = 32; adiv = 8; astep = 1024; E.O = Y; E.ldc = 8192; }
                    else if (k == 8) { g.Bt = (const bf16_t*)(W + WO_G); nN = 32; E.kind = pg8::EK_GATE; E.O = MERGED; E.Y = Y; }
                    else if (k == 9) { g.A = MERGED; g.Bt = (const bf16_t*)(W + WO_O); E.kind = pg8::EK_RES; E.xin = XBc; E.xob = XBc; E.ssq = ssA; }
                    else if (k == 11 && j == 0) { g.A = XBc; g.Bt = (const bf16_t*)(W + WO_1); nN = 32; E.kind = pg8::EK_RELU2; E.O = FFH; E.ldc = 8192; E.rsq = ssA; }
                    else if (k == 11) { g.A = P16; g.lda = 256; g.Bt = (const bf16_t*)(W + WO_PP); g.ldb = 256; g.K = 256; E.O = U; E.ldc = 2048; }
                    else if (k == 12) { g.A = FFH; g.lda = 8192; g.Bt = (const bf16_t*)(W + WO_2); g.ldb = 8192; g.K = 8192; E.kind = pg8::EK_RES; E.xin = XBc; E.xob = H; E.ssq = ssB; }
                    else { g.Bt = (const bf16_t*)(W + WO_PG); E.kind = pg8::EK_PLE; E.Y = U; E.xin = H; E.rsq = ssB; if (layer == 1) E.xof = a.out + (size_t)m0 * DM; else E.xob = XBc; }
                    pg8::Order S; S.init(nM, nN, G, (bx + G - coff) % G, rep, adiv, astep);
#ifndef NO_GEMM
                    pg8::gemm_phase<true>(lds, g, S, E, tid);
#endif
                    coff = (coff + (nM * nN) % G) % G;
                }
            }
        }
        if (pid + 1 < a.ph_hi) { if (pid == a.ph_lo) grid.sync(); else xcd_barrier(xbar); }
    }
}

extern "C" void kernel_launch(void* const* d_in, const int* in_sizes, int n_in, void* d_out, int out_size, void* d_ws, size_t ws_size, hipStream_t stream) {
    static int grid = 0;
    if (grid == 0) {
        if (n_in != 33 || out_size != TALL * DM || ws_size < WS_END) { fprintf(stderr, "kernel_launch: unexpected shapes (n_in %d out %d ws %zu need %zu)\n", n_in, out_size, ws_size, (size_t)WS_END); grid = -1; return; }
        int dev = 0, cus = 0, per_cu = 0;
        hipGetDevice(&dev); hipDeviceGetAttribute(&cus, hipDeviceAttributeMultiprocessorCount, dev);
        if (hipFuncSetAttribute((const void*)mega, hipFuncAttributeMaxDynamicSharedMemorySize, LDS_BYTES) != hipSuccess) { fprintf(stderr, "kernel_launch: hipFuncSetAttribute failed\n"); grid = -1; return; }
        if (hipOccupancyMaxActiveBlocksPerMultiprocessor(&per_cu, (const void*)mega, 512, LDS_BYTES) != hipSuccess || per_cu < 1) per_cu = 1;
        (void)hipGetLastError();
        grid = cus * per_cu;
        if (grid <= 0) grid = 256;
    }
    if (grid < 0) return;
    hipMemsetAsync((char*)d_ws + WS_CTL, 0, 32768, stream);
    Args a{};
    for (int i = 0; i < 33; ++i) a.in[i] = (const float*)d_in[i];
    a.out = (float*)d_out; a.ws = (unsigned char*)d_ws;
    constexpr int NPH = 50;
#if COOP
    a.ph_lo = 0; a.ph_hi = NPH;
    void* args[] = {&a};
    hipError_t e = hipLaunchCooperativeKernel((const void*)mega, dim3(grid), dim3(512), args, LDS_BYTES, stream);
    if (e != hipSuccess) fprintf(stderr, "cooperative launch failed: %s (grid %d)\n", hipGetErrorString(e), grid);
#else
    for (int p = 0; p < NPH; ++p) { a.ph_lo = p; a.ph_hi = p + 1; hipLaunchKernelGGL(mega, dim3(grid), dim3(512), LDS_BYTES, stream, a); }
#endif
}
```

Before: 16.10 ms.

## Software-pipeline attention LDS loads, batch post-norm rows, reverse GEMM tile order

Restructures the attention tile inner loop to prefetch K and V fragments from LDS several MFMAs ahead, and narrows the scheduling barrier mask. The residual epilogue becomes a template specialised per kind with a different unroll grouping. The per-row norm/rope passes now load all fields before computing. Gated-merge and FF2 GEMM phases traverse M tiles in reverse, presumably to reuse data still cached from the previous phase. An NCHUNK switch is added to allow more row chunks, but it defaults to 2, so the chunking is unchanged. Prefetching raises register pressure and may lower occupancy.

```diff
diff --git a/kernel.hip b/kernel.hip
--- a/kernel.hip
+++ b/kernel.hip
@@ -9,6 +9,9 @@
 #endif
 #ifndef ATTN_V2
 #define ATTN_V2 1
+#endif
+#ifndef NCHUNK
+#define NCHUNK 2
 #endif
 
 #define LAS __attribute__((address_space(3)))
@@ -88,14 +91,14 @@
 struct Gemm { const bf16_t* A; const bf16_t* Bt; int lda, ldb, K; };
 
 struct Order {
-    int nM, nN, nwg, G, c, rep, adiv; long astep;
-    __device__ void init(int nM_, int nN_, int G_, int c_, int rep_, int adiv_, long astep_) { nM = nM_; nN = nN_; nwg = nM * nN; G = G_; c = c_; rep = rep_; adiv = adiv_; astep = astep_; }
+    int nM, nN, nwg, G, c, rep, adiv, rev; long astep;
+    __device__ void init(int nM_, int nN_, int G_, int c_, int rep_, int adiv_, long astep_, int rev_ = 0) { nM = nM_; nN = nN_; nwg = nM * nN; G = G_; c = c_; rep = rep_; adiv = adiv_; astep = astep_; rev = rev_; }
     __device__ bool next(int i, Unit& u) const {
         const int t = i / rep, sub = i - t * rep;
         const long L = (long)t * G + c; if (L >= nwg) return false;
         int wgid = (int)L; { const int q = nwg / NXCD, r = nwg % NXCD, xcd = wgid % NXCD, off = wgid / NXCD; wgid = (xcd < r ? xcd * (q + 1) : r * (q + 1) + (xcd - r) * q) + off; }
         const int nig = WGM * nN, gid = wgid / nig, fm = gid * WGM, gsz = (nM - fm) < WGM ? (nM - fm) : WGM;
-        u.pm = fm + ((wgid % nig) % gsz); const int pn = (wgid % nig) / gsz; u.pn = pn + sub * nN; u.aoff = (long)(pn / adiv) * astep; return true;
+        u.pm = fm + ((wgid % nig) % gsz); if (rev) u.pm = nM - 1 - u.pm; const int pn = (wgid % nig) / gsz; u.pn = pn + sub * nN; u.aoff = (long)(pn / adiv) * astep; return true;
     }
 };
 
@@ -148,22 +151,28 @@
                     u32x2 w; w.x = cvt_pk_bf16(r[0], r[1]); w.y = cvt_pk_bf16(r[2], r[3]);
                     *(u32x2*)(O + (size_t)row * 2048 + oc) = w; }
             }
-        } else {
-#pragma unroll
-            for (int aq = 0; aq < 4; ++aq) { const int ai = aq >> 1, mb = (aq & 1) * 2;
-                u32x4 xv[4][2], yv[4][2]; float rsv[4];
-#pragma unroll
-                for (int m = mb; m < mb + 2; ++m) { const int row = row0 + ai * HALF + m * 16;
-                    rsv[m] = (kind == EK_PLE) ? row_rs(rsq + (size_t)row * 32, fq) : 1.f;
-#pragma unroll
-                    for (int bj = 0; bj < 2; ++bj) { const int col = col0 + bj * HALF; xv[m][bj] = *(const u32x4*)(xin + (size_t)row * DM + col);
-                        if (kind == EK_PLE) yv[m][bj] = *(const u32x4*)(Y + (size_t)row * 2048 + col); } }
-#pragma unroll
-                for (int m = mb; m < mb + 2; ++m) { const int row = row0 + ai * HALF + m * 16; const float rs = rsv[m]; float sq = 0.f;
+        } else if (kind == EK_RES) res_part<false, 4>(acc, u, wc, fq, row0, col0);
+        else res_part<true, 2>(acc, u, wc, fq, row0, col0);
+    }
+    template <bool PLE, int MB>
+    __device__ __forceinline__ void res_part(const f32x4 (&acc)[2][2][4][2], const Unit& u, int wc, int fq, int row0, int col0) const {
+#pragma unroll
+        for (int ai = 0; ai < 2; ++ai)
+#pragma unroll
+            for (int mb = 0; mb < 4; mb += MB) {
+                u32x4 xv[MB][2], yv[MB][2]; float rsv[MB];
+#pragma unroll
+                for (int mm = 0; mm < MB; ++mm) { const int row = row0 + ai * HALF + (mb + mm) * 16;
+                    rsv[mm] = PLE ? row_rs(rsq + (size_t)row * 32, fq) : 1.f;
+#pragma unroll
+                    for (int bj = 0; bj < 2; ++bj) { const int col = col0 + bj * HALF; xv[mm][bj] = *(const u32x4*)(xin + (size_t)row * DM + col);
+                        if (PLE) yv[mm][bj] = *(const u32x4*)(Y + (size_t)row * 2048 + col); } }
+#pragma unroll
+                for (int mm = 0; mm < MB; ++mm) { const int m = mb + mm; const int row = row0 + ai * HALF + m * 16; const float rs = rsv[mm]; float sq = 0.f;
 #pragma unroll
                     for (int bj = 0; bj < 2; ++bj) { const int col = col0 + bj * HALF; f32x4 v0 = acc[ai][bj][m][0], v1 = acc[ai][bj][m][1];
-                        const u32x4 xb = xv[m][bj];
-                        if (kind == EK_PLE) { const u32x4 y = yv[m][bj]; v0 = v0 * rs; v1 = v1 * rs;
+                        const u32x4 xb = xv[mm][bj];
+                        if (PLE) { const u32x4 y = yv[mm][bj]; v0 = v0 * rs; v1 = v1 * rs;
                             v0[0] = sigmoidf_fast(v0[0]) * bf_lo(y.x); v0[1] = sigmoidf_fast(v0[1]) * bf_hi(y.x); v0[2] = sigmoidf_fast(v0[2]) * bf_lo(y.y); v0[3] = sigmoidf_fast(v0[3]) * bf_hi(y.y);
                             v1[0] = sigmoidf_fast(v1[0]) * bf_lo(y.z); v1[1] = sigmoidf_fast(v1[1]) * bf_hi(y.z); v1[2] = sigmoidf_fast(v1[2]) * bf_lo(y.w); v1[3] = sigmoidf_fast(v1[3]) * bf_hi(y.w); }
                         f32x4 n0, n1;
@@ -175,7 +184,6 @@
                         if (ssq) sq += (n0[0] * n0[0] + n0[1] * n0[1]) + (n0[2] * n0[2] + n0[3] * n0[3]) + (n1[0] * n1[0] + n1[1] * n1[1]) + (n1[2] * n1[2] + n1[3] * n1[3]); }
                     if (ssq) { sq += __shfl_xor(sq, 16); sq += __shfl_xor(sq, 32); if (fq == 0) ssq[(size_t)row * 32 + u.pn * 4 + wc] = sq; } }
             }
-        }
     }
 };
 
@@ -386,18 +394,22 @@
     for (int e = 0; e < 8; ++e) { const float pv = __shfl_xor(f[e], 4); float sn, cs; sincos_rev(pos * rope_inv(i0 + e), sn, cs); f[e] = f[e] * cs + sgn * pv * sn; }
 }
 __device__ __forceinline__ void post1_row(const Args& a, int layer, bf16_t* P, int tseq, int lane) {
-    float f[8];
+    float fq[8], fk[8], fcq[8], fckv[8], gq[8], gk[8], d0[8], d1[8], d2[8], dk[8];
+    const int l2 = lane & 31;
+    load8(P + PC_AQ + 8 * lane, fq); load8(P + PC_AK + 8 * lane, fk); load8(P + PC_BCQ + 8 * lane, fcq); load8(P + PC_BCKV + 8 * lane, fckv);
+    load8(P + PC_CQ + 8 * lane, gq); load8(P + PC_CK + 8 * l2, gk);
+    load8(P + PC_DQ + 8 * lane, d0); load8(P + PC_DQ + 512 + 8 * lane, d1); load8(P + PC_DQ + 1024 + 8 * lane, d2); load8(P + PC_DK + 8 * lane, dk);
     const float sA = 0.125f * LOG2E, sC = 0.08838834764831845f * LOG2E;
-    load8(P + PC_AQ + 8 * lane, f); norm8<8>(f, a.in[I_AQN] + layer * 64, sA, lane); store8(P + PC_AQ + 8 * lane, f);
-    load8(P + PC_AK + 8 * lane, f); norm8<8>(f, a.in[I_AKN] + layer * 64, 1.f, lane); store8(P + PC_AK + 8 * lane, f);
-    load8(P + PC_BCQ + 8 * lane, f); norm8<64>(f, a.in[I_BCQN] + layer * 512, 1.f, lane); store8(P + PC_BCQ + 8 * lane, f);
-    load8(P + PC_BCKV + 8 * lane, f); norm8<64>(f, a.in[I_BCKVN] + layer * 512, 1.f, lane); store8(P + PC_BCKV + 8 * lane, f);
     const float rowpos = (float)(tseq >> 6), colpos = (float)(tseq & 63);
-    load8(P + PC_CQ + 8 * lane, f); norm8<16>(f, a.in[I_CQN] + layer * 128, sC, lane); axial_rope8(f, rowpos, colpos, lane); store8(P + PC_CQ + 8 * lane, f);
-    { const int l2 = lane & 31; load8(P + PC_CK + 8 * l2, f); norm8<16>(f, a.in[I_CKN] + layer * 128, 1.f, lane); axial_rope8(f, rowpos, colpos, lane); if (lane < 32) store8(P + PC_CK + 8 * l2, f); }
-#pragma unroll
-    for (int p = 0; p < 3; ++p) { load8(P + PC_DQ + 512 * p + 8 * lane, f); norm8<16>(f, a.in[I_DQN] + layer * 128, sC, lane); store8(P + PC_DQ + 512 * p + 8 * lane, f); }
-    load8(P + PC_DK + 8 * lane, f); norm8<16>(f, a.in[I_DKN] + layer * 128, 1.f, lane); store8(P + PC_DK + 8 * lane, f);
+    norm8<8>(fq, a.in[I_AQN] + layer * 64, sA, lane); norm8<8>(fk, a.in[I_AKN] + layer * 64, 1.f, lane);
+    norm8<64>(fcq, a.in[I_BCQN] + layer * 512, 1.f, lane); norm8<64>(fckv, a.in[I_BCKVN] + layer * 512, 1.f, lane);
+    norm8<16>(gq, a.in[I_CQN] + layer * 128, sC, lane); axial_rope8(gq, rowpos, colpos, lane);
+    norm8<16>(gk, a.in[I_CKN] + layer * 128, 1.f, lane); axial_rope8(gk, rowpos, colpos, lane);
+    norm8<16>(d0, a.in[I_DQN] + layer * 128, sC, lane); norm8<16>(d1, a.in[I_DQN] + layer * 128, sC, lane); norm8<16>(d2, a.in[I_DQN] + layer * 128, sC, lane);
+    norm8<16>(dk, a.in[I_DKN] + layer * 128, 1.f, lane);
+    store8(P + PC_AQ + 8 * lane, fq); store8(P + PC_AK + 8 * lane, fk); store8(P + PC_BCQ + 8 * lane, fcq); store8(P + PC_BCKV + 8 * lane, fckv);
+    store8(P + PC_CQ + 8 * lane, gq); if (lane < 32) store8(P + PC_CK + 8 * l2, gk);
+    store8(P + PC_DQ + 8 * lane, d0); store8(P + PC_DQ + 512 + 8 * lane, d1); store8(P + PC_DQ + 1024 + 8 * lane, d2); store8(P + PC_DK + 8 * lane, dk);
 }
 __device__ __forceinline__ void mla_norm_rope(float (&f)[8], float (&r)[4], const float* g, float scale, float pos, int lane) {
     const int j = lane & 15;
@@ -420,12 +432,15 @@
 __device__ __forceinline__ void post2_row(const Args& a, int layer, bf16_t* Q, bf16_t* Kr, const bf16_t* P, int tseq, int lane) {
     const int h = lane >> 4, j = lane & 15; const float pos = (float)tseq;
     float f[8], r[4];
-    { bf16_t* q = Q + h * 192; load8(q + 8 * j, f); const u32x2 v = *(const u32x2*)(q + 128 + 4 * j); r[0] = bf_lo(v.x); r[1] = bf_hi(v.x); r[2] = bf_lo(v.y); r[3] = bf_hi(v.y);
-      mla_norm_rope(f, r, a.in[I_BQN] + layer * 192, 0.07216878364870323f * LOG2E, pos, lane);
-      store8(q + 8 * j, f); u32x2 w; w.x = cvt_pk_bf16(r[0], r[1]); w.y = cvt_pk_bf16(r[2], r[3]); *(u32x2*)(q + 128 + 4 * j) = w; }
-    { bf16_t* k = Kr + h * 192; load8(k + 8 * j, f); const u32x2 v = *(const u32x2*)(P + PC_BKR + 4 * j); r[0] = bf_lo(v.x); r[1] = bf_hi(v.x); r[2] = bf_lo(v.y); r[3] = bf_hi(v.y);
-      mla_norm_rope(f, r, a.in[I_BKN] + layer * 192, 1.f, pos, lane);
-      store8(k + 8 * j, f); u32x2 w; w.x = cvt_pk_bf16(r[0], r[1]); w.y = cvt_pk_bf16(r[2], r[3]); *(u32x2*)(k + 128 + 4 * j) = w; }
+    float f2[8], r2[4];
+    bf16_t* q = Q + h * 192; bf16_t* k = Kr + h * 192;
+    load8(q + 8 * j, f); const u32x2 vq = *(const u32x2*)(q + 128 + 4 * j); load8(k + 8 * j, f2); const u32x2 vk = *(const u32x2*)(P + PC_BKR + 4 * j);
+    r[0] = bf_lo(vq.x); r[1] = bf_hi(vq.x); r[2] = bf_lo(vq.y); r[3] = bf_hi(vq.y);
+    r2[0] = bf_lo(vk.x); r2[1] = bf_hi(vk.x); r2[2] = bf_lo(vk.y); r2[3] = bf_hi(vk.y);
+    mla_norm_rope(f, r, a.in[I_BQN] + layer * 192, 0.07216878364870323f * LOG2E, pos, lane);
+    mla_norm_rope(f2, r2, a.in[I_BKN] + layer * 192, 1.f, pos, lane);
+    store8(q + 8 * j, f); { u32x2 w; w.x = cvt_pk_bf16(r[0], r[1]); w.y = cvt_pk_bf16(r[2], r[3]); *(u32x2*)(q + 128 + 4 * j) = w; }
+    store8(k + 8 * j, f2); { u32x2 w; w.x = cvt_pk_bf16(r2[0], r2[1]); w.y = cvt_pk_bf16(r2[2], r2[3]); *(u32x2*)(k + 128 + 4 * j) = w; }
 }
 
 struct AState { float m, l; f32x16 o[4]; };
@@ -573,7 +588,11 @@
     }
 }
 __device__ __forceinline__ void attn_phase(const Args& a, const AttnBufs& B, int layer, int chunk, unsigned* ctr, int lane, LAS float* stash) {
+#if NCHUNK == 2
     const int npr = chunk == 0 ? 1 : 0, nsm = chunk == 0 ? 4 : 12, TC = chunk == 0 ? 16384 : 24576;
+#else
+    const int npr = chunk == 0 ? 1 : 0, nsm = chunk == 0 ? 0 : 4, TC = 8192;
+#endif
     const int nP = npr * 1024, nS = nsm * 256, nD = TC / 8, total = 3 * nP + 3 * nS + nD;
     for (;;) {
         unsigned uu = 0; if (lane == 0) uu = atomicAdd(ctr, 1u);
@@ -599,7 +618,12 @@
 
 template <int NS, int RSK, bool USETAB>
 __device__ __forceinline__ void a2_tile(AState& st, LAS unsigned char* bb, int kfo, int vfo, const bf16x8 (&qf)[NS], const float* tpk, float iv) {
-#define A2_SB() __builtin_amdgcn_sched_barrier(0x0124)
+#define A2_SB() __builtin_amdgcn_sched_barrier(0x0024)
+#define A2_LDK0(s_) (*(const LAS bf16x8*)(bb + kfo + 32 * (s_)))
+#define A2_LDK1(s_) (*(const LAS bf16x8*)(bb + kfo + 32 * RSK + 32 * (s_)))
+#define A2_LDV0(i_) (*(const LAS bf16x8*)(bb + vfo + (32 * ((i_) & 3)) * A2_RSV + 32 * ((i_) >> 2)))
+#define A2_LDV1(i_) (*(const LAS bf16x8*)(bb + vfo + (32 * ((i_) & 3)) * A2_RSV + 64 + 32 * ((i_) >> 2)))
+    constexpr int PD = 3;
     f32x4 tb[8];
     if (USETAB) {
 #pragma unroll
@@ -609,13 +633,19 @@
     for (int r = 0; r < 16; ++r) ini[r] = iv;
     u32x4 pw[4];
     float mx = -3.0e38f, ps = 0.f;
-#pragma unroll
-    for (int s = 0; s < NS; ++s) { const bf16x8 kf0 = *(const LAS bf16x8*)(bb + kfo + 32 * s); sc0 = __builtin_amdgcn_mfma_f32_32x32x16_bf16(kf0, qf[s], s == 0 ? ini : sc0, 0, 0, 0); }
+    bf16x8 ka[NS], kb[NS], va[8], vb[8];
+#pragma unroll
+    for (int s = 0; s < PD; ++s) ka[s] = A2_LDK0(s);
     A2_SB();
 #pragma unroll
     for (int s = 0; s < NS; ++s) {
-        const bf16x8 kf1 = *(const LAS bf16x8*)(bb + kfo + 32 * RSK + 32 * s);
-        sc1 = __builtin_amdgcn_mfma_f32_32x32x16_bf16(kf1, qf[s], s == 0 ? ini : sc1, 0, 0, 0);
+        if (s + PD < NS) ka[s + PD] = A2_LDK0(s + PD); else kb[s + PD - NS] = A2_LDK1(s + PD - NS);
+        sc0 = __builtin_amdgcn_mfma_f32_32x32x16_bf16(ka[s], qf[s], s == 0 ? ini : sc0, 0, 0, 0);
+        A2_SB(); }
+#pragma unroll
+    for (int s = 0; s < NS; ++s) {
+        if (s + PD < NS) kb[s + PD] = A2_LDK1(s + PD); else va[s + PD - NS] = A2_LDV0(s + PD - NS);
+        sc1 = __builtin_amdgcn_mfma_f32_32x32x16_bf16(kb[s], qf[s], s == 0 ? ini : sc1, 0, 0, 0);
         A2_SB();
 #pragma unroll
         for (int pp = (8 * s) / NS; pp < (8 * (s + 1)) / NS; ++pp) {
@@ -630,8 +660,8 @@
         const bf16x8 pf0 = __builtin_bit_cast(bf16x8, pw[0]), pf1 = __builtin_bit_cast(bf16x8, pw[1]);
 #pragma unroll
         for (int i = 0; i < 8; ++i) { const int h = i >> 2, d = i & 3;
-            const bf16x8 v = *(const LAS bf16x8*)(bb + vfo + (32 * d) * A2_RSV + 32 * h);
-            st.o[d] = __builtin_amdgcn_mfma_f32_32x32x16_bf16(v, h ? pf1 : pf0, st.o[d], 0, 0, 0);
+            if (i + PD < 8) va[i + PD] = A2_LDV0(i + PD); else vb[i + PD - 8] = A2_LDV1(i + PD - 8);
+            st.o[d] = __builtin_amdgcn_mfma_f32_32x32x16_bf16(va[i], h ? pf1 : pf0, st.o[d], 0, 0, 0);
             A2_SB();
             { const int pp = i; float x0 = sc1[2 * pp], x1 = sc1[2 * pp + 1];
               if (USETAB) { x0 += tb[4 + ((2 * pp) >> 2)][(2 * pp) & 3]; x1 += tb[4 + ((2 * pp + 1) >> 2)][(2 * pp + 1) & 3]; }
@@ -644,8 +674,9 @@
         const bf16x8 pf2 = __builtin_bit_cast(bf16x8, pw[2]), pf3 = __builtin_bit_cast(bf16x8, pw[3]);
 #pragma unroll
         for (int i = 0; i < 8; ++i) { const int h = i >> 2, d = i & 3;
-            const bf16x8 v = *(const LAS bf16x8*)(bb + vfo + (32 * d) * A2_RSV + 64 + 32 * h);
-            st.o[d] = __builtin_amdgcn_mfma_f32_32x32x16_bf16(v, h ? pf3 : pf2, st.o[d], 0, 0, 0); }
+            if (i + PD < 8) vb[i + PD] = A2_LDV1(i + PD);
+            st.o[d] = __builtin_amdgcn_mfma_f32_32x32x16_bf16(vb[i], h ? pf3 : pf2, st.o[d], 0, 0, 0);
+            A2_SB(); }
     }
     st.l += ps;
     mx = fmaxf(mx, __shfl_xor(mx, 32));
@@ -657,6 +688,10 @@
             for (int r = 0; r < 16; ++r) st.o[d][r] *= alpha;
     }
 #undef A2_SB
+#undef A2_LDK0
+#undef A2_LDK1
+#undef A2_LDV0
+#undef A2_LDV1
 }
 template <int DKL, int DK, bool TAB, bool FARC = false>
 __device__ __forceinline__ void attn2_pass(AState& st, LAS unsigned char* buf, const bf16_t* qp, int koff, const bf16_t* Kg, long ldk, const bf16_t* Vg, long ldv,
@@ -775,7 +810,11 @@
     }
 }
 __device__ __forceinline__ void attn2_phase(const Args& a, const AttnBufs& B, int layer, int chunk, unsigned* ctr, int tid, int lane, int wave, LAS unsigned char* lds) {
+#if NCHUNK == 2
     const int npr = chunk == 0 ? 1 : 0, nsm = chunk == 0 ? 4 : 12, TC = chunk == 0 ? 16384 : 24576;
+#else
+    const int npr = chunk == 0 ? 1 : 0, nsm = chunk == 0 ? 0 : 4, TC = 8192;
+#endif
     const int c0 = npr * 128, c1 = npr * 128, c2 = npr * 256, c3 = TC / 64, c4 = nsm * 32, c5 = nsm * 32, c6 = nsm * 64;
     const int total = c0 + c1 + c2 + c3 + c4 + c5 + c6;
     volatile LAS int* uw = (volatile LAS int*)(lds + 131072);
@@ -889,7 +928,7 @@
         int tid = threadIdx.x; asm volatile("" : "+v"(tid));
         const int lane = tid & 63, wave = __builtin_amdgcn_readfirstlane(tid >> 6);
         const int gw = bx * 8 + wave, ngw = G * 8;
-        const int layer = pid / 25, q = pid % 25;
+        const int layer = pid / (1 + 12 * NCHUNK), q = pid % (1 + 12 * NCHUNK);
         if (q == 0) {
             if (layer == 0) build_tables(a.in[I_RELB], tabA, tabD, bx * 512 + tid, G * 512);
 #ifndef NO_CONV
@@ -897,7 +936,11 @@
 #endif
         } else {
             const int chunk = (q - 1) / 12, kidx = (q - 1) % 12; const int k = kidx < 9 ? kidx + 1 : (kidx == 9 ? 11 : (kidx == 10 ? 12 : 15));
+#if NCHUNK == 2
             const int m0 = chunk == 0 ? 0 : 16384, TC = chunk == 0 ? 16384 : 24576, nMt = TC / 256;
+#else
+            const int m0 = chunk * 8192, TC = 8192, nMt = TC / 256;
+#endif
 #ifdef NO_ROWS
             if (0) {
 #else
@@ -922,9 +965,9 @@
                 AttnBufs B{PROJ, VT, QB, KB, VTB, BR, tabA, tabD};
 #ifndef NO_ATTN
                 #if ATTN_V2
-                attn2_phase(a, B, layer, chunk, ctl + 64 * (layer * 2 + chunk), tid, lane, wave, lds);
+                attn2_phase(a, B, layer, chunk, ctl + 64 * (layer * NCHUNK + chunk), tid, lane, wave, lds);
 #else
-                attn_phase(a, B, layer, chunk, ctl + 64 * (layer * 2 + chunk), lane, (LAS float*)(lds + wave * 16384));
+                attn_phase(a, B, layer, chunk, ctl + 64 * (layer * NCHUNK + chunk), lane, (LAS float*)(lds + wave * 16384));
 #endif
 #endif
             } else {
@@ -947,7 +990,7 @@
                     else if (k == 11) { g.A = P16; g.lda = 256; g.Bt = (const bf16_t*)(W + WO_PP); g.ldb = 256; g.K = 256; E.O = U; E.ldc = 2048; }
                     else if (k == 12) { g.A = FFH; g.lda = 8192; g.Bt = (const bf16_t*)(W + WO_2); g.ldb = 8192; g.K = 8192; E.kind = pg8::EK_RES; E.xin = XBc; E.xob = H; E.ssq = ssB; }
                     else { g.Bt = (const bf16_t*)(W + WO_PG); E.kind = pg8::EK_PLE; E.Y = U; E.xin = H; E.rsq = ssB; if (layer == 1) E.xof = a.out + (size_t)m0 * DM; else E.xob = XBc; }
-                    pg8::Order S; S.init(nM, nN, G, (bx + G - coff) % G, rep, adiv, astep);
+                    pg8::Order S; S.init(nM, nN, G, (bx + G - coff) % G, rep, adiv, astep, (k == 8 || k == 12) ? 1 : 0);
 #ifndef NO_GEMM
                     pg8::gemm_phase<true>(lds, g, S, E, tid);
 #endif
@@ -976,7 +1019,7 @@
     Args a{};
     for (int i = 0; i < 33; ++i) a.in[i] = (const float*)d_in[i];
     a.out = (float*)d_out; a.ws = (unsigned char*)d_ws;
-    constexpr int NPH = 50;
+    constexpr int NPH = 2 * (1 + 12 * NCHUNK);
 #if COOP
     a.ph_lo = 0; a.ph_hi = NPH;
     void* args[] = {&a};
```

New measurement: 15.99 ms. Within noise of the previous version (-0.6%).
